# Kernel tuning notes

Hardware: AMD Instinct MI355X
Metric: run time of the kernel (lower is better)

The kernel has to match this reference:

```python
"""Hybrid bidirectional encoder block (1 layer) with parallel gated token mixers and a PEER channel mixer.

Per layer l:
  h    = RMSNorm(x)
  proj = h @ W_in            single combined projection, columns partitioned into
                             [HGRN2 q | HGRN2 i | HGRN2 f_fwd | HGRN2 f_bwd | HGRN2 out-gate |
                              conv B | conv C | conv h | memory-attn q | 3 merge gates]
  A: bidirectional HGRN2 (4 heads, state 128x128, chunkwise), group RMSNorm, swish output gate
  B: short gated conv  y = B * conv3(C * h), centred depthwise width-3
  M: 4-head cross-attention into 256 memory tokens (mem)
  each branch projected to D_MODEL, merged with per-channel sigmoid gates, one output projection
  x    = x + W_out(sum_n sigmoid(g_n) * W_n(branch_n))
  x    = x + PEER(RMSNorm(x))   8 heads, product keys 128x128 -> 16384 single-neuron experts
  y    = RMSNorm_final(x)
Inputs: x (BATCH, SEQ, D_MODEL), mem (BATCH, 256, D_MODEL), per-layer weights.
Output: (BATCH, SEQ, D_MODEL).
"""
import jax, jax.numpy as jnp
from jax import lax

D_MODEL = 1024
BATCH = 16
SEQ = 2048
DEPTH = 1

EPS = 1e-6
N_MEM = 256
BRANCH_WIDTH = 512
N_BRANCH = 3
HG_HEADS = 4
HG_DK = 128
HG_DV = 128
HG_WIDTH = HG_HEADS * HG_DV
HG_CHUNK = 64
SC_WIDTH = BRANCH_WIDTH
SC_KERNEL = 3
MX_HEADS = 4
MX_HD = 128
MX_WIDTH = MX_HEADS * MX_HD
IN_SPLITS = tuple(BRANCH_WIDTH * i for i in range(1, 10))
IN_COLS = 9 * BRANCH_WIDTH + N_BRANCH * D_MODEL
PEER_HEADS = 8
PEER_NKEYS = 128
PEER_N = PEER_NKEYS * PEER_NKEYS
PEER_DQ = 256
PEER_TOPK = 16
PEER_TOKEN_BLOCK = 128


def rms_norm(x, g):
    xf = x.astype(jnp.float32)
    y = xf * lax.rsqrt(jnp.mean(xf * xf, axis=-1, keepdims=True) + EPS)
    return (y * g.astype(jnp.float32)).astype(x.dtype)


def hgrn2_chunk_scan(q, k, v, log_f):
    """Forward-direction HGRN2 recurrence in chunkwise form (float32).
    S_t = diag(f_t) S_{t-1} + k_t v_t^T,  o_t = S_t^T q_t.
    q, k, log_f: (B, S, H, DK); v: (B, S, H, DV) -> (B, S, H, DV)."""
    B, S, H, _ = q.shape
    C = HG_CHUNK
    n = S // C
    to_chunks = lambda t: t.reshape(B, n, C, H, t.shape[-1]).transpose(0, 3, 1, 2, 4)
    q, k, v, log_f = map(to_chunks, (q, k, v, log_f))
    G = jnp.cumsum(log_f, axis=3)
    G_ref = G[:, :, :, C // 2 - 1:C // 2, :]
    q_r = q * jnp.exp(G - G_ref)
    k_r = k * jnp.exp(G_ref - G)
    scores = jnp.einsum('bhncd,bhnsd->bhncs', q_r, k_r)
    mask = jnp.tril(jnp.ones((C, C), dtype=bool))
    intra = jnp.einsum('bhncs,bhnse->bhnce', jnp.where(mask, scores, 0.0), v)
    G_last = G[:, :, :, -1:, :]
    dS = jnp.einsum('bhncd,bhnce->bhnde', k * jnp.exp(G_last - G), v)
    decay = jnp.exp(G_last[:, :, :, 0, :])

    def step(S_prev, inp):
        dS_c, dec_c = inp
        return dec_c[..., None] * S_prev + dS_c, S_prev

    S0 = jnp.zeros((B, H, q.shape[-1], v.shape[-1]), jnp.float32)
    _, S_start = lax.scan(step, S0, (jnp.moveaxis(dS, 2, 0), jnp.moveaxis(decay, 2, 0)))
    S_start = jnp.moveaxis(S_start, 0, 2)
    inter = jnp.einsum('bhncd,bhnde->bhnce', q * jnp.exp(G), S_start)
    o = intra + inter
    return o.transpose(0, 2, 3, 1, 4).reshape(B, S, H, v.shape[-1])


def hgrn2_direction(q, v, z, lb, reverse):
    """One scan direction with its own forget-gate logits z and lower bound lb."""
    B, S = z.shape[:2]
    zf = z.astype(jnp.float32)
    log_f = jnp.log(lb + (1.0 - lb) * jax.nn.sigmoid(zf))
    k = (1.0 - lb) * jax.nn.sigmoid(-zf)
    heads = lambda t: t.reshape(B, S, HG_HEADS, HG_DK)
    args = (heads(q), heads(k), v.reshape(B, S, HG_HEADS, HG_DV), heads(log_f))
    if reverse:
        args = tuple(jnp.flip(t, axis=1) for t in args)
    o = hgrn2_chunk_scan(*args)
    return jnp.flip(o, axis=1) if reverse else o


def token_mixers(h, mem, w_in, lb, hg_norm_g, sc_conv_w, mem_norm_g, w_mem_kv, w_branch, w_out):
    B, S, _ = h.shape
    proj = h @ w_in
    hq, hi, hf_fwd, hf_bwd, hg, sb, sc, sh, mq, gates = jnp.split(proj, IN_SPLITS, axis=-1)

    q = jax.nn.silu(hq.astype(jnp.float32))
    v = hi.astype(jnp.float32)
    o = hgrn2_direction(q, v, hf_fwd, lb[0], False) + hgrn2_direction(q, v, hf_bwd, lb[1], True)
    o = o * lax.rsqrt(jnp.mean(o * o, axis=-1, keepdims=True) + EPS)
    y_hg = (o.reshape(B, S, HG_WIDTH) * hg_norm_g.astype(jnp.float32)
            * jax.nn.silu(hg.astype(jnp.float32))).astype(h.dtype)

    u = sc * sh
    conv = lax.conv_general_dilated(u, sc_conv_w[:, None, :], window_strides=(1,), padding='SAME',
                                    dimension_numbers=('NWC', 'WIO', 'NWC'),
                                    feature_group_count=SC_WIDTH)
    y_sc = sb * conv

    m = rms_norm(mem, mem_norm_g)
    mk, mv = jnp.split(m @ w_mem_kv, 2, axis=-1)
    qh = mq.reshape(B, S, MX_HEADS, MX_HD)
    kh = mk.reshape(B, N_MEM, MX_HEADS, MX_HD)
    vh = mv.reshape(B, N_MEM, MX_HEADS, MX_HD)
    logits = jnp.einsum('bshd,bmhd->bhsm', qh, kh).astype(jnp.float32) * (MX_HD ** -0.5)
    p = jax.nn.softmax(logits, axis=-1).astype(h.dtype)
    y_mx = jnp.einsum('bhsm,bmhd->bshd', p, vh).reshape(B, S, MX_WIDTH)

    branches = jnp.stack([y_hg, y_sc, y_mx], axis=2)
    projected = jnp.einsum('bsnc,ncd->bsnd', branches, w_branch)
    gate = jax.nn.sigmoid(gates.reshape(B, S, N_BRANCH, D_MODEL))
    merged = jnp.sum(gate * projected, axis=2)
    return merged @ w_out


def peer(h, w_q, sub_keys, u, v):
    """Product-key retrieval over PEER_N single-neuron experts."""
    B, S, D = h.shape
    T = B * S
    hf = h.reshape(T, D)
    q = (hf @ w_q).reshape(T, PEER_HEADS, 2, PEER_DQ // 2).astype(jnp.float32)
    s = jnp.einsum('thpd,hpkd->thpk', q, sub_keys.astype(jnp.float32))
    top_s, top_i = lax.top_k(s, PEER_TOPK)
    cand_s = (top_s[:, :, 0, :, None] + top_s[:, :, 1, None, :]).reshape(T, PEER_HEADS, -1)
    cand_i = (top_i[:, :, 0, :, None] * PEER_NKEYS + top_i[:, :, 1, None, :]).reshape(T, PEER_HEADS, -1)
    best_s, best_pos = lax.top_k(cand_s, PEER_TOPK)
    expert_idx = jnp.take_along_axis(cand_i, best_pos, axis=-1)
    gate = jax.nn.softmax(best_s, axis=-1).astype(h.dtype)

    nb = T // PEER_TOKEN_BLOCK

    def block(args):
        xb, idxb, gb = args
        ub = jnp.take(u, idxb, axis=0)
        act = jax.nn.gelu(jnp.einsum('td,thkd->thk', xb, ub), approximate=False)
        vb = jnp.take(v, idxb, axis=0)
        return jnp.einsum('thk,thkd->td', gb * act, vb)

    out = lax.map(block, (hf.reshape(nb, PEER_TOKEN_BLOCK, D),
                          expert_idx.reshape(nb, PEER_TOKEN_BLOCK, PEER_HEADS, PEER_TOPK),
                          gate.reshape(nb, PEER_TOKEN_BLOCK, PEER_HEADS, PEER_TOPK)))
    return out.reshape(B, S, D)


def setup_inputs(seed: int = 0) -> dict:
    key = jax.random.key(seed)
    ks = jax.random.split(key, 20)
    f32 = jnp.float32
    nrm = lambda k, shape, scale: jax.random.normal(k, shape, f32) * scale
    gain = lambda k, shape: 1.0 + 0.05 * jax.random.normal(k, shape, f32)
    return {
        "x": nrm(ks[0], (BATCH, SEQ, D_MODEL), 1.0),
        "mem": nrm(ks[1], (BATCH, N_MEM, D_MODEL), 1.0),
        "norm_mix_g": gain(ks[2], (DEPTH, D_MODEL)),
        "w_in": nrm(ks[3], (DEPTH, D_MODEL, IN_COLS), D_MODEL ** -0.5),
        "hg_lb": nrm(ks[4], (DEPTH + 1, 2, HG_WIDTH), 0.1),
        "hg_norm_g": gain(ks[5], (DEPTH, HG_WIDTH)),
        "sc_conv_w": nrm(ks[6], (DEPTH, SC_KERNEL, SC_WIDTH), SC_KERNEL ** -0.5),
        "mem_norm_g": gain(ks[7], (DEPTH, D_MODEL)),
        "w_mem_kv": nrm(ks[8], (DEPTH, D_MODEL, 2 * MX_WIDTH), D_MODEL ** -0.5),
        "w_branch": nrm(ks[9], (DEPTH, N_BRANCH, BRANCH_WIDTH, D_MODEL), BRANCH_WIDTH ** -0.5),
        "w_out": nrm(ks[10], (DEPTH, D_MODEL, D_MODEL), D_MODEL ** -0.5),
        "norm_ffn_g": gain(ks[11], (DEPTH, D_MODEL)),
        "peer_w_q": nrm(ks[12], (DEPTH, D_MODEL, PEER_HEADS * PEER_DQ), D_MODEL ** -0.5),
        "peer_sub_keys": nrm(ks[13], (DEPTH, PEER_HEADS, 2, PEER_NKEYS, PEER_DQ // 2), (PEER_DQ // 2) ** -0.5),
        "peer_u": nrm(ks[14], (DEPTH, PEER_N, D_MODEL), D_MODEL ** -0.5),
        "peer_v": nrm(ks[15], (DEPTH, PEER_N, D_MODEL), D_MODEL ** -0.5),
        "final_norm_g": gain(ks[16], (D_MODEL,)),
    }


def reference(x, mem, norm_mix_g, w_in, hg_lb, hg_norm_g, sc_conv_w, mem_norm_g, w_mem_kv,
              w_branch, w_out, norm_ffn_g, peer_w_q, peer_sub_keys, peer_u, peer_v, final_norm_g):
    lb_table = jnp.cumsum(jax.nn.softmax(hg_lb.astype(jnp.float32), axis=0), axis=0)
    for l in range(DEPTH):
        h = rms_norm(x, norm_mix_g[l])
        x = x + token_mixers(h, mem, w_in[l], lb_table[l], hg_norm_g[l], sc_conv_w[l],
                             mem_norm_g[l], w_mem_kv[l], w_branch[l], w_out[l])
        h = rms_norm(x, norm_ffn_g[l])
        x = x + peer(h, peer_w_q[l], peer_sub_keys[l], peer_u[l], peer_v[l])
    return rms_norm(x, final_norm_g)
```

## Files before the change

### kernel.hip

```cpp
#include <hip/hip_runtime.h>
#include <cstdio>
#include <cstdint>

#ifndef MK_N_LAUNCHES
#define MK_N_LAUNCHES 1
#endif

#define LAS __attribute__((address_space(3)))
#define GAS __attribute__((address_space(1)))
typedef unsigned short bf16;
typedef short bf16x8 __attribute__((ext_vector_type(8)));
typedef short s16x4 __attribute__((ext_vector_type(4)));
typedef short v4i16_t __attribute__((ext_vector_type(4)));
typedef float f32x2 __attribute__((ext_vector_type(2)));
typedef float f32x4 __attribute__((ext_vector_type(4)));
typedef float f32x16 __attribute__((ext_vector_type(16)));
typedef unsigned u32x2 __attribute__((ext_vector_type(2)));
typedef unsigned u32x4 __attribute__((ext_vector_type(4)));
typedef __bf16 bf16x2_t __attribute__((ext_vector_type(2)));
typedef GAS unsigned gu32;
#define RLX_AGENT __ATOMIC_RELAXED, __HIP_MEMORY_SCOPE_AGENT
#define DI __device__ __forceinline__

constexpr int D_MODEL = 1024, BATCH = 16, SEQ = 2048, T_ALL = BATCH * SEQ;
constexpr int NGRP = 2, BG = BATCH / NGRP, TG = BG * SEQ;
constexpr int PC = 7680;
constexpr int C_HQ = 0, C_HI = 512, C_FF = 1024, C_FB = 1536, C_HG = 2048, C_SB = 2560, C_SC = 3072, C_SH = 3584, C_MQ = 4096, C_GATE = 4608;
constexpr int NMEM = 256, CHUNK = 64, NCHUNK = SEQ / CHUNK;
constexpr float EPS = 1e-6f;

constexpr size_t MiB = 1u << 20;
constexpr size_t WS_CTL = 0, CTL_ZERO_BYTES = 1 * MiB;
constexpr size_t WS_LB = 1 * MiB;
constexpr size_t WS_SSP = 2 * MiB;
constexpr size_t WS_DEC = 4 * MiB;
constexpr size_t WS_WIN = 5 * MiB, WS_WKV = 20 * MiB, WS_WBR = 22 * MiB, WS_WOUT = 25 * MiB, WS_WQ = 27 * MiB, WS_KBD = 31 * MiB;
constexpr size_t WS_MN = 32 * MiB, WS_KMEM = 40 * MiB, WS_VT = 44 * MiB;
constexpr size_t WS_XG = 48 * MiB;
constexpr size_t WS_YHG = 112 * MiB, WS_YSC = 128 * MiB, WS_YMX = 144 * MiB;
constexpr size_t WS_DS = 160 * MiB;
constexpr size_t WS_MACC = 160 * MiB;
constexpr size_t WS_MERGED = 224 * MiB;
constexpr size_t WS_PROJ = 256 * MiB;
constexpr size_t WS_U = 496 * MiB, WS_V = 504 * MiB;
constexpr size_t WS_Q = 176 * MiB;
constexpr size_t WS_S = 256 * MiB;
constexpr size_t WS_END = 512 * MiB;
constexpr size_t OUT_SST = 64 * MiB;

constexpr int LDS_BYTES = 160 * 1024;
constexpr int MISC_OFF = LDS_BYTES - 512;
constexpr int NWAVES = 8;

DI unsigned f2bf(float f) { unsigned u = __builtin_bit_cast(unsigned, f); return (u + 0x7fffu + ((u >> 16) & 1u)) >> 16; }
DI unsigned pk2(float lo, float hi) { return f2bf(lo) | (f2bf(hi) << 16); }
DI float bf2f(unsigned short b) { return __builtin_bit_cast(float, (unsigned)b << 16); }
DI float bflo(unsigned w) { return __builtin_bit_cast(float, w << 16); }
DI float bfhi(unsigned w) { return __builtin_bit_cast(float, w & 0xffff0000u); }
DI float wave_sum(float v) {
#pragma unroll
    for (int o = 1; o < 64; o <<= 1) v += __shfl_xor(v, o);
    return v;
}
DI unsigned cvtpk(float lo, float hi) { f32x2 v = {lo, hi}; bf16x2_t b = __builtin_convertvector(v, bf16x2_t); return __builtin_bit_cast(unsigned, b); }
template <int CTRL> DI unsigned dpp_u(unsigned v) { return (unsigned)__builtin_amdgcn_update_dpp(0, (int)v, CTRL, 0xF, 0xF, false); }
template <int CTRL> DI float dpp_f(float v) { return __builtin_bit_cast(float, __builtin_amdgcn_update_dpp(0, __builtin_bit_cast(int, v), CTRL, 0xF, 0xF, false)); }
DI float bperm_f(int addr, float v) { return __builtin_bit_cast(float, __builtin_amdgcn_ds_bpermute(addr, __builtin_bit_cast(int, v))); }
DI unsigned row_max16(unsigned m) { m = max(m, dpp_u<0xB1>(m)); m = max(m, dpp_u<0x4E>(m)); m = max(m, dpp_u<0x141>(m)); return max(m, dpp_u<0x140>(m)); }
DI float row_sum16(float v) { v += dpp_f<0xB1>(v); v += dpp_f<0x4E>(v); v += dpp_f<0x141>(v); return v + dpp_f<0x140>(v); }

DI float fast_sig(float z) { return __builtin_amdgcn_rcpf(1.0f + __builtin_amdgcn_exp2f(-1.4426950408889634f * z)); }
DI float sigmoidf_(float z) { return 1.0f / (1.0f + __expf(-z)); }

namespace pg8 {
constexpr int BM = 256, BK = 64, HALF = 128, HTB = HALF * BK * 2, STAGE_BYTES = 8 * HTB, NXCD = 8, WGM = 8;
__host__ __device__ __forceinline__ int lds_byte(int r, int c) { const int st = (r >> 4) * 2 + (c >> 5), rr = r & 15, cc = c & 31, ob = rr * 64 + cc * 2; return st * 1024 + (ob ^ (((ob >> 9) & 1) << 5)); }
__host__ __device__ __forceinline__ void stage_rc(int b, int& R, int& C) { const int st = b / 1024, sb = b % 1024, swz = sb ^ (((sb >> 9) & 1) << 5); R = (st >> 1) * 16 + swz / 64; C = (st & 1) * 32 + (swz % 64) / 2; }
__host__ __device__ __forceinline__ int perm32(int rho) { const int n = rho >> 4, i = rho & 15; return 8 * (i >> 2) + 4 * n + (i & 3); }

struct Unit { int pm, pn, z; };
struct Gemm { int lda, ldb, K; };

struct StaticOrder {
    int nM, nN, nwg, G, c;
    __device__ void init(int M, int N, int G_, int c_) { nM = M / BM; nN = N / BM; nwg = nM * nN; G = G_; c = c_; }
    __device__ bool tile(int i, Unit& u) const {
        const long L = (long)i * G + c; if (L >= nwg) return false;
        int wgid = (int)L; { const int q = nwg / NXCD, r = nwg % NXCD, xcd = wgid % NXCD, off = wgid / NXCD; wgid = (xcd < r ? xcd * (q + 1) : r * (q + 1) + (xcd - r) * q) + off; }
        const int nig = WGM * nN, gid = wgid / nig, fm = gid * WGM, gsz = (nM - fm) < WGM ? (nM - fm) : WGM;
        u.pm = fm + ((wgid % nig) % gsz); u.pn = (wgid % nig) / gsz; u.z = 0; return true;
    }
};

DI unsigned cvt_pk_bf16(float lo, float hi) { return cvtpk(lo, hi); }

template <class Epi, class Sched, bool ALIGN_EPI, bool SP2>
DI void gemm_phase(LAS unsigned char* lds, const Gemm g, const Sched& S, const Epi& E) {
    int tid_ = threadIdx.x; asm volatile("" : "+v"(tid_));
    const int tid = tid_, wid = __builtin_amdgcn_readfirstlane(tid >> 6), lane = tid & 63, wr = wid >> 2, wc = wid & 3, fr = lane & 15, fq = lane >> 4;
    int K_ = g.K; asm volatile("" : "+s"(K_));
    const int K = K_, nt = K / BK;
    unsigned voffA[2], voffB[2];
#pragma unroll
    for (int i = 0; i < 2; ++i) { int R, C; stage_rc(tid * 16 + i * 8192, R, C); const int Rb = Epi::PERM ? ((R & ~31) + perm32(R & 31)) : R;
        voffA[i] = (unsigned)(R * g.lda + C) * 2u; voffB[i] = (unsigned)(Rb * g.ldb + C) * 2u; }
    const size_t kstep = (size_t)(BK * 2);
    const size_t hA = (size_t)HALF * g.lda * 2, hB = (size_t)HALF * g.ldb * 2;
    const unsigned ldsw = (unsigned)wid * 1024u;
    const int aoff = lds_byte(wr * 64 + fr, fq * 8), boff = lds_byte(wc * 32 + fr, fq * 8);
#define PG8_SA(b, h) (((b) * 2 + (h)) * HTB)
#define PG8_SB(b, h) ((4 + (b) * 2 + (h)) * HTB)
#define PG8_STAGE(bufoff, gbase, voff) do { _Pragma("unroll") for (int _i = 0; _i < 2; ++_i) \
        __builtin_amdgcn_global_load_lds((const unsigned*)((const char*)(gbase) + (voff)[_i]), (LAS unsigned*)(lds + (bufoff) + ldsw + _i * 8192), 16, 0, 0); } while (0)
#define PG8_LDA(dst, b, h) do { _Pragma("unroll") for (int m = 0; m < 4; ++m) _Pragma("unroll") for (int k = 0; k < 2; ++k) dst[m][k] = *(const LAS bf16x8*)(lds + PG8_SA(b, h) + aoff + m * 2048 + k * 1024); } while (0)
#define PG8_LDB(dst, b, h) do { _Pragma("unroll") for (int n = 0; n < 2; ++n) _Pragma("unroll") for (int k = 0; k < 2; ++k) dst[n][k] = *(const LAS bf16x8*)(lds + PG8_SB(b, h) + boff + n * 2048 + k * 1024); } while (0)
#define PG8_MMA(ai, bj, At, Bt) do { __builtin_amdgcn_s_setprio(1); _Pragma("unroll") for (int m = 0; m < 4; ++m) _Pragma("unroll") for (int n = 0; n < 2; ++n) _Pragma("unroll") for (int k = 0; k < 2; ++k) \
        acc[ai][bj][m][n] = __builtin_amdgcn_mfma_f32_16x16x32_bf16(Bt[n][k], At[m][k], acc[ai][bj][m][n], 0, 0, 0); __builtin_amdgcn_s_setprio(0); } while (0)
#define PG8_WAIT_V(n) asm volatile("s_waitcnt vmcnt(" #n ")" ::: "memory")
#define PG8_WAIT_L(n) asm volatile("s_waitcnt lgkmcnt(" #n ")" ::: "memory")
#define PG8_BAR __builtin_amdgcn_s_barrier()
#define PG8_SCHED __builtin_amdgcn_sched_barrier(0)
    Unit cur, nxt; int ui = 0;
    if (!S.next(0, cur)) return;
    f32x4 acc[2][2][4][2];
#pragma unroll
    for (int a = 0; a < 2; ++a)
#pragma unroll
        for (int b = 0; b < 2; ++b)
#pragma unroll
            for (int m = 0; m < 4; ++m)
#pragma unroll
                for (int n = 0; n < 2; ++n) acc[a][b][m][n] = (f32x4){0.f, 0.f, 0.f, 0.f};
    bf16x8 At[4][2], B0[2][2], B1[2][2];
    const char* cA = S.a_base(cur); const char* cB = S.b_base(cur);
    if constexpr (SP2) {
        PG8_STAGE(PG8_SB(0, 0), cB, voffB); PG8_STAGE(PG8_SB(0, 1), cB + hB, voffB); PG8_STAGE(PG8_SA(0, 0), cA, voffA); PG8_STAGE(PG8_SA(0, 1), cA + hA, voffA);
        if (wr == 1) PG8_BAR;
        PG8_WAIT_V(2); PG8_BAR;
        PG8_STAGE(PG8_SB(1, 0), cB + kstep, voffB); PG8_STAGE(PG8_SA(1, 0), cA + kstep, voffA); PG8_STAGE(PG8_SB(1, 1), cB + hB + kstep, voffB);
        PG8_WAIT_V(6); PG8_BAR;
    } else {
        PG8_STAGE(PG8_SB(0, 0), cB, voffB); PG8_STAGE(PG8_SA(0, 0), cA, voffA); PG8_STAGE(PG8_SB(0, 1), cB + hB, voffB); PG8_STAGE(PG8_SA(0, 1), cA + hA, voffA);
        if (wr == 1) PG8_BAR;
        PG8_WAIT_V(4); PG8_BAR;
        PG8_STAGE(PG8_SB(1, 0), cB + kstep, voffB); PG8_STAGE(PG8_SA(1, 0), cA + kstep, voffA); PG8_STAGE(PG8_SB(1, 1), cB + hB + kstep, voffB);
        PG8_WAIT_V(6); PG8_BAR;
    }
    for (;;) {
        const bool has_next = S.next(ui + 1, nxt);
        const char* nA = has_next ? S.a_base(nxt) : cA; const char* nB = has_next ? S.b_base(nxt) : cB;
        for (int t = 0; t < nt; t += 2) {
            const bool last = (t == nt - 2);
            const char* a1 = cA + (size_t)(t + 1) * kstep;
            const char* a2 = last ? nA : cA + (size_t)(t + 2) * kstep; const char* b2 = last ? nB : cB + (size_t)(t + 2) * kstep;
            const char* a3 = a2 + kstep; const char* b3 = b2 + kstep;
            if constexpr (SP2) {
            PG8_LDB(B0, 0, 0); PG8_LDB(B1, 0, 1); PG8_SCHED; PG8_LDA(At, 0, 0); PG8_STAGE(PG8_SA(1, 1), a1 + hA, voffA);
            PG8_WAIT_V(8); PG8_WAIT_L(0); PG8_BAR; PG8_MMA(0, 0, At, B0); PG8_MMA(0, 1, At, B1); PG8_BAR; PG8_SCHED;
            PG8_LDA(At, 0, 1); PG8_STAGE(PG8_SB(0, 0), b2, voffB); PG8_STAGE(PG8_SB(0, 1), b2 + hB, voffB); PG8_STAGE(PG8_SA(0, 0), a2, voffA);
            PG8_WAIT_V(8); PG8_WAIT_L(0); PG8_BAR; PG8_MMA(1, 0, At, B0); PG8_MMA(1, 1, At, B1); PG8_BAR; PG8_SCHED;
            PG8_LDB(B0, 1, 0); PG8_LDB(B1, 1, 1); PG8_SCHED; PG8_LDA(At, 1, 0); PG8_STAGE(PG8_SA(0, 1), a2 + hA, voffA);
            PG8_WAIT_V(8); PG8_WAIT_L(0); PG8_BAR; PG8_MMA(0, 0, At, B0); PG8_MMA(0, 1, At, B1); PG8_BAR; PG8_SCHED;
            PG8_LDA(At, 1, 1); PG8_STAGE(PG8_SB(1, 0), b3, voffB); PG8_STAGE(PG8_SB(1, 1), b3 + hB, voffB); PG8_STAGE(PG8_SA(1, 0), a3, voffA);
            PG8_WAIT_V(8); PG8_WAIT_L(0); PG8_BAR; PG8_MMA(1, 0, At, B0); PG8_MMA(1, 1, At, B1); PG8_BAR; PG8_SCHED;
            } else {
            PG8_LDB(B0, 0, 0); PG8_SCHED; PG8_LDA(At, 0, 0); PG8_STAGE(PG8_SA(1, 1), a1 + hA, voffA);
            PG8_WAIT_L(8); PG8_BAR; PG8_WAIT_L(0); PG8_MMA(0, 0, At, B0); PG8_BAR; PG8_SCHED;
            PG8_LDB(B1, 0, 1); PG8_STAGE(PG8_SB(0, 0), b2, voffB);
            PG8_BAR; PG8_WAIT_L(0); PG8_MMA(0, 1, At, B1); PG8_BAR;
            PG8_LDA(At, 0, 1); PG8_STAGE(PG8_SA(0, 0), a2, voffA);
            PG8_BAR; PG8_WAIT_L(0); PG8_MMA(1, 0, At, B0); PG8_BAR; PG8_SCHED;
            PG8_STAGE(PG8_SB(0, 1), b2 + hB, voffB);
            PG8_WAIT_V(6); PG8_BAR; PG8_MMA(1, 1, At, B1); PG8_BAR;
            PG8_LDB(B0, 1, 0); PG8_SCHED; PG8_LDA(At, 1, 0); PG8_STAGE(PG8_SA(0, 1), a2 + hA, voffA);
            PG8_WAIT_L(8); PG8_BAR; PG8_WAIT_L(0); PG8_MMA(0, 0, At, B0); PG8_BAR; PG8_SCHED;
            PG8_LDB(B1, 1, 1); PG8_STAGE(PG8_SB(1, 0), b3, voffB);
            PG8_BAR; PG8_WAIT_L(0); PG8_MMA(0, 1, At, B1); PG8_BAR;
            PG8_LDA(At, 1, 1); PG8_STAGE(PG8_SA(1, 0), a3, voffA);
            PG8_BAR; PG8_WAIT_L(0); PG8_MMA(1, 0, At, B0); PG8_BAR; PG8_SCHED;
            PG8_STAGE(PG8_SB(1, 1), b3 + hB, voffB);
            PG8_WAIT_V(6); PG8_BAR; PG8_MMA(1, 1, At, B1); PG8_BAR;
            }
        }
        if constexpr (ALIGN_EPI) { if (wr == 0) PG8_BAR; }
        E(acc, cur, wr, wc, fr, fq);
        if (!has_next) break;
#pragma unroll
        for (int a = 0; a < 2; ++a)
#pragma unroll
            for (int b = 0; b < 2; ++b)
#pragma unroll
                for (int m = 0; m < 4; ++m)
#pragma unroll
                    for (int n = 0; n < 2; ++n) acc[a][b][m][n] = (f32x4){0.f, 0.f, 0.f, 0.f};
        cur = nxt; cA = nA; cB = nB; ++ui;
        if constexpr (ALIGN_EPI) { if (wr == 1) PG8_BAR; }
    }
    PG8_WAIT_V(0);
    if constexpr (!ALIGN_EPI) { if (wr == 0) PG8_BAR; }
    PG8_BAR;
#undef PG8_SA
#undef PG8_SB
#undef PG8_STAGE
#undef PG8_LDA
#undef PG8_LDB
#undef PG8_MMA
#undef PG8_WAIT_V
#undef PG8_WAIT_L
#undef PG8_BAR
#undef PG8_SCHED
}
}

namespace pg8 {
struct PlainOrder : StaticOrder {
    const char* A; const char* Bt; size_t a_tile, b_tile;
    __device__ bool next(int i, Unit& u) const { return tile(i, u); }
    DI const char* a_base(const Unit& u) const { return A + (size_t)u.pm * a_tile; }
    DI const char* b_base(const Unit& u) const { return Bt + (size_t)u.pn * b_tile; }
};
struct InOrder : StaticOrder {
    const char* H; const char* Win; const char* Mn; const char* Wkv; int n_extra;
    __device__ bool next(int i, Unit& u) const {
        const long L = (long)i * G + c;
        if (L >= (long)nwg + n_extra) return false;
        Unit t; t.pm = 0; t.pn = 0; t.z = 0;
        const bool main_tile = L < nwg;
        if (main_tile) (void)tile(i, t);
        const int e = (int)(L - nwg);
        const int pm1 = e >> 1, pn1 = e & 1, pm2 = (e - 32) >> 4, pn2 = (e - 32) & 15; const bool k1 = e < 32;
        u.pm = main_tile ? t.pm : (k1 ? pm1 : pm2); u.pn = main_tile ? t.pn : (k1 ? pn1 : pn2); u.z = main_tile ? 0 : (k1 ? 1 : 2);
        return true;
    }
    DI const char* a_base(const Unit& u) const { const long d1 = Mn - H, d2 = (Wkv + (size_t)512 * 1024 * 2) - H; return H + ((u.z == 1) ? d1 : 0L) + ((u.z == 2) ? d2 : 0L) + (size_t)u.pm * (256 * 1024 * 2); }
    DI const char* b_base(const Unit& u) const { const long d1 = Wkv - Win, d2 = Mn - Win; return Win + ((u.z == 1) ? d1 : 0L) + ((u.z == 2) ? d2 : 0L) + (size_t)u.pn * (256 * 1024 * 2); }
};
struct EpiIn {
    static constexpr bool PERM = true;
    bf16* proj; bf16* kmem; bf16* vt;
    DI void operator()(const f32x4 (&acc)[2][2][4][2], const Unit& u, int wr, int wc, int fr, int fq) const {
        const long dk = kmem - proj, dv = vt - proj; bf16* O = proj + ((u.z == 1) ? dk : 0L) + ((u.z == 2) ? dv : 0L); const int ldc = PC + ((u.z == 1) ? 512 - PC : 0) + ((u.z == 2) ? BATCH * NMEM - PC : 0);
        const int row0 = u.pm * BM + wr * 64 + fr, col0 = u.pn * BM + wc * 32 + 8 * fq;
#pragma unroll
        for (int ai = 0; ai < 2; ++ai)
#pragma unroll
            for (int m = 0; m < 4; ++m) { bf16* rowp = O + (size_t)(row0 + ai * HALF + m * 16) * ldc + col0;
#pragma unroll
                for (int bj = 0; bj < 2; ++bj) { const f32x4 v0 = acc[ai][bj][m][0], v1 = acc[ai][bj][m][1];
                    u32x4 w; w.x = cvt_pk_bf16(v0[0], v0[1]); w.y = cvt_pk_bf16(v0[2], v0[3]); w.z = cvt_pk_bf16(v1[0], v1[1]); w.w = cvt_pk_bf16(v1[2], v1[3]);
                    *(u32x4*)(rowp + bj * HALF) = w; } }
    }
};
struct BranchOrder : StaticOrder {
    const char* Y; const char* Wb;
    __device__ bool next(int i, Unit& u) const { if (!tile(i / 3, u)) return false; u.z = i % 3; return true; }
    DI const char* a_base(const Unit& u) const { return Y + (size_t)u.z * (16 * MiB) + (size_t)u.pm * (256 * 512 * 2); }
    DI const char* b_base(const Unit& u) const { return Wb + (size_t)u.z * (1024 * 512 * 2) + (size_t)u.pn * (256 * 512 * 2); }
};
struct ScoreOrder : StaticOrder {
    const char* Q; const char* Kbd;
    __device__ bool next(int i, Unit& u) const { return tile(i, u); }
    DI const char* a_base(const Unit& u) const { return Q + (size_t)u.pm * (256 * 2048 * 2) + (size_t)u.pn * 512; }
    DI const char* b_base(const Unit& u) const { return Kbd + (size_t)u.pn * (256 * 256 * 2); }
};

struct EpiBf16 {
    static constexpr bool PERM = true;
    bf16* O; int ldc;
    DI void operator()(const f32x4 (&acc)[2][2][4][2], const Unit& u, int wr, int wc, int fr, int fq) const {
        const int row0 = u.pm * BM + wr * 64 + fr, col0 = u.pn * BM + wc * 32 + 8 * fq;
#pragma unroll
        for (int ai = 0; ai < 2; ++ai)
#pragma unroll
            for (int m = 0; m < 4; ++m) { bf16* rowp = O + (size_t)(row0 + ai * HALF + m * 16) * ldc + col0;
#pragma unroll
                for (int bj = 0; bj < 2; ++bj) { const f32x4 v0 = acc[ai][bj][m][0], v1 = acc[ai][bj][m][1];
                    u32x4 w; w.x = cvt_pk_bf16(v0[0], v0[1]); w.y = cvt_pk_bf16(v0[2], v0[3]); w.z = cvt_pk_bf16(v1[0], v1[1]); w.w = cvt_pk_bf16(v1[2], v1[3]);
                    *(u32x4*)(rowp + bj * HALF) = w; } }
    }
};
struct EpiQ {
    static constexpr bool PERM = true;
    bf16* O; int ldc; const float* ssp;
    DI void operator()(const f32x4 (&acc)[2][2][4][2], const Unit& u, int wr, int wc, int fr, int fq) const {
        const int row0 = u.pm * BM + wr * 64 + fr, col0 = u.pn * BM + wc * 32 + 8 * fq;
#pragma unroll
        for (int ai = 0; ai < 2; ++ai)
#pragma unroll
            for (int m = 0; m < 4; ++m) { const int row = row0 + ai * HALF + m * 16; const f32x4* sp = (const f32x4*)(ssp + (size_t)row * 16);
                const f32x4 s0 = sp[0], s1 = sp[1], s2 = sp[2], s3 = sp[3];
                const float ss = ((s0[0] + s0[1]) + (s0[2] + s0[3])) + ((s1[0] + s1[1]) + (s1[2] + s1[3])) + ((s2[0] + s2[1]) + (s2[2] + s2[3])) + ((s3[0] + s3[1]) + (s3[2] + s3[3]));
                const float rs = 1.0f / sqrtf(ss * (1.0f / 1024.0f) + EPS);
                bf16* rowp = O + (size_t)row * ldc + col0;
#pragma unroll
                for (int bj = 0; bj < 2; ++bj) { const f32x4 v0 = acc[ai][bj][m][0] * rs, v1 = acc[ai][bj][m][1] * rs;
                    u32x4 w; w.x = cvt_pk_bf16(v0[0], v0[1]); w.y = cvt_pk_bf16(v0[2], v0[3]); w.z = cvt_pk_bf16(v1[0], v1[1]); w.w = cvt_pk_bf16(v1[2], v1[3]);
                    *(u32x4*)(rowp + bj * HALF) = w; }
                asm volatile("" ::: "memory"); }
    }
};
struct EpiF32 {
    static constexpr bool PERM = false;
    float* C; int ldc;
    DI void operator()(const f32x4 (&acc)[2][2][4][2], const Unit& u, int wr, int wc, int fr, int fq) const {
        const int row0 = u.pm * BM + wr * 64 + fr, col0 = u.pn * BM + wc * 32 + 4 * fq;
#pragma unroll
        for (int ai = 0; ai < 2; ++ai)
#pragma unroll
            for (int m = 0; m < 4; ++m) { float* rowp = C + (size_t)(row0 + ai * HALF + m * 16) * ldc + col0;
#pragma unroll
                for (int bj = 0; bj < 2; ++bj)
#pragma unroll
                    for (int n = 0; n < 2; ++n) *(f32x4*)(rowp + bj * HALF + n * 16) = acc[ai][bj][m][n]; }
    }
};
struct EpiBranch {
    static constexpr bool PERM = true;
    const bf16* proj; bf16* gbuf; bf16* merged;
    DI void operator()(const f32x4 (&acc)[2][2][4][2], const Unit& u, int wr, int wc, int fr, int fq) const {
        const int row0 = u.pm * BM + wr * 64 + fr, col0 = u.pn * BM + wc * 32 + 8 * fq;
#pragma unroll
        for (int ai = 0; ai < 2; ++ai)
#pragma unroll
            for (int m = 0; m < 4; ++m) { const int row = row0 + ai * HALF + m * 16;
#pragma unroll
                for (int bj = 0; bj < 2; ++bj) { const int col = col0 + bj * HALF;
                    const u32x4 gw = *(const u32x4*)(proj + (size_t)row * PC + C_GATE + u.z * 1024 + col);
                    f32x4 v0 = acc[ai][bj][m][0], v1 = acc[ai][bj][m][1];
                    v0[0] *= fast_sig(bflo(gw.x)); v0[1] *= fast_sig(bfhi(gw.x)); v0[2] *= fast_sig(bflo(gw.y)); v0[3] *= fast_sig(bfhi(gw.y));
                    v1[0] *= fast_sig(bflo(gw.z)); v1[1] *= fast_sig(bfhi(gw.z)); v1[2] *= fast_sig(bflo(gw.w)); v1[3] *= fast_sig(bfhi(gw.w));
                    const size_t off = (size_t)row * 1024 + col;
                    if (u.z == 2) { const u32x4 p0 = *(const u32x4*)(gbuf + off), p1 = *(const u32x4*)(gbuf + (size_t)TG * 1024 + off);
                        v0[0] += bflo(p0.x) + bflo(p1.x); v0[1] += bfhi(p0.x) + bfhi(p1.x); v0[2] += bflo(p0.y) + bflo(p1.y); v0[3] += bfhi(p0.y) + bfhi(p1.y);
                        v1[0] += bflo(p0.z) + bflo(p1.z); v1[1] += bfhi(p0.z) + bfhi(p1.z); v1[2] += bflo(p0.w) + bflo(p1.w); v1[3] += bfhi(p0.w) + bfhi(p1.w); }
                    u32x4 w; w.x = cvt_pk_bf16(v0[0], v0[1]); w.y = cvt_pk_bf16(v0[2], v0[3]); w.z = cvt_pk_bf16(v1[0], v1[1]); w.w = cvt_pk_bf16(v1[2], v1[3]);
                    *(u32x4*)((u.z == 2 ? merged : gbuf + (size_t)u.z * TG * 1024) + off) = w; }
                asm volatile("" ::: "memory"); }
    }
};
struct EpiOut {
    static constexpr bool PERM = true;
    const float* x; float* x1; bf16* xg; const float* gffn; float* ssp;
    DI void operator()(const f32x4 (&acc)[2][2][4][2], const Unit& u, int wr, int wc, int fr, int fq) const {
        const int row0 = u.pm * BM + wr * 64 + fr, col0 = u.pn * BM + wc * 32 + 8 * fq;
        f32x4 g0[2], g1[2];
#pragma unroll
        for (int bj = 0; bj < 2; ++bj) { g0[bj] = *(const f32x4*)(gffn + col0 + bj * HALF); g1[bj] = *(const f32x4*)(gffn + col0 + bj * HALF + 4); }
#pragma unroll
        for (int ai = 0; ai < 2; ++ai)
#pragma unroll
            for (int m = 0; m < 4; ++m) { const int row = row0 + ai * HALF + m * 16; float ss = 0.f;
#pragma unroll
                for (int bj = 0; bj < 2; ++bj) { const size_t off = (size_t)row * 1024 + col0 + bj * HALF;
                    const f32x4 v0 = acc[ai][bj][m][0] + *(const f32x4*)(x + off), v1 = acc[ai][bj][m][1] + *(const f32x4*)(x + off + 4);
                    *(f32x4*)(x1 + off) = v0; *(f32x4*)(x1 + off + 4) = v1;
                    ss += (v0[0] * v0[0] + v0[1] * v0[1]) + (v0[2] * v0[2] + v0[3] * v0[3]) + (v1[0] * v1[0] + v1[1] * v1[1]) + (v1[2] * v1[2] + v1[3] * v1[3]);
                    const f32x4 a = v0 * g0[bj], b = v1 * g1[bj];
                    u32x4 w; w.x = cvt_pk_bf16(a[0], a[1]); w.y = cvt_pk_bf16(a[2], a[3]); w.z = cvt_pk_bf16(b[0], b[1]); w.w = cvt_pk_bf16(b[2], b[3]);
                    *(u32x4*)(xg + off) = w; }
                ss += __shfl_xor(ss, 16); ss += __shfl_xor(ss, 32);
                if (fq == 0) ssp[(size_t)row * 16 + u.pn * 4 + wc] = ss;
                asm volatile("" ::: "memory"); }
    }
};
}

#define XB_TMO      128
#define XB_XCNT(j)  (256  + 64 * (j))
#define XB_XSUB(j)  (1280 + 64 * (j))
#define XB_XGEN(j)  (2304 + 64 * (j))
#define XB_TOP      3328
#define XB_TOPGEN   3392
#define XCD_BAR_WORDS 3456
#define XB_SPIN_CAP (1u << 18)
constexpr int CW_BAR = 4096;

DI unsigned xb_ld(unsigned* p)              { return __hip_atomic_load(p, __ATOMIC_RELAXED, __HIP_MEMORY_SCOPE_AGENT); }
DI unsigned xb_add(unsigned* p, unsigned v) { return __hip_atomic_fetch_add(p, v, __ATOMIC_RELAXED, __HIP_MEMORY_SCOPE_AGENT); }
DI unsigned xb_xcc_id() { return (unsigned)__builtin_amdgcn_s_getreg((3 << 11) | 20) & 0xFu; }
#define XB_SPIN(cond, bar) do { unsigned _sp = 0; while (cond) { __builtin_amdgcn_s_sleep(1); \
    if ((++_sp & 255u) == 0u) { if (xb_ld(&(bar)[XB_TMO])) break; if (_sp > XB_SPIN_CAP) { atomicAdd(&(bar)[XB_TMO], 1u); break; } } } } while (0)

struct XcdBarrier { unsigned* bar; unsigned x; volatile LAS unsigned* st; };

DI XcdBarrier xcd_barrier_post(unsigned* bar, volatile LAS unsigned* st) {
    XcdBarrier b; b.bar = bar; b.x = xb_xcc_id(); b.st = st;
    if (threadIdx.x == 0) (void)xb_add(&bar[XB_XCNT(b.x)], 1u);
    return b;
}
DI void xcd_barrier_complete(unsigned* bar, unsigned x, unsigned& nloc, unsigned& nx) {
    const unsigned G = gridDim.x * gridDim.y * gridDim.z;
    unsigned sum, cnt, mine, sp = 0u;
    for (;;) {
        sum = 0u; cnt = 0u; mine = 0u;
#pragma unroll
        for (unsigned j = 0; j < 16; ++j) { const unsigned c = xb_ld(&bar[XB_XCNT(j)]); sum += c; cnt += (c > 0u) ? 1u : 0u; mine = (j == x) ? c : mine; }
        if (sum == G) break;
        __builtin_amdgcn_s_sleep(1);
        if ((++sp & 255u) == 0u) { if (xb_ld(&bar[XB_TMO])) break; if (sp > XB_SPIN_CAP) { atomicAdd(&bar[XB_TMO], 1u); break; } }
    }
    nloc = mine > 0u ? mine : 1u; nx = cnt > 0u ? cnt : 1u;
}
DI void xcd_barrier(const XcdBarrier& b) {
    asm volatile("s_waitcnt vmcnt(0)" ::: "memory");
    __syncthreads();
    if (threadIdx.x == 0) {
        unsigned* bar = b.bar;
        __builtin_amdgcn_s_waitcnt(0);
        unsigned nloc = b.st[0], nx = b.st[1];
        if (nloc == 0u) { xcd_barrier_complete(bar, b.x, nloc, nx); b.st[0] = nloc; b.st[1] = nx; }
        const unsigned old = xb_add(&bar[XB_XSUB(b.x)], 1u);
        const unsigned gen = old / nloc;
        if (old + 1u == (gen + 1u) * nloc) {
            __builtin_amdgcn_fence(__ATOMIC_RELEASE, "agent");
            asm volatile("s_waitcnt vmcnt(0)" ::: "memory");
            const unsigned og = xb_add(&bar[XB_TOP], 1u);
            const unsigned tg = og / nx;
            if (og + 1u == (tg + 1u) * nx) xb_add(&bar[XB_TOPGEN], 1u);
            else XB_SPIN(xb_ld(&bar[XB_TOPGEN]) == tg, bar);
            __builtin_amdgcn_fence(__ATOMIC_ACQUIRE, "agent");
            xb_add(&bar[XB_XGEN(b.x)], 1u);
            asm volatile("s_waitcnt vmcnt(0)" ::: "memory");
        } else {
            XB_SPIN(xb_ld(&bar[XB_XGEN(b.x)]) == gen, bar);
            __builtin_amdgcn_fence(__ATOMIC_ACQUIRE, "agent");
            asm volatile("s_waitcnt vmcnt(0)" ::: "memory");
        }
    }
    __syncthreads();
}

struct Frame {
    LAS unsigned char* lds;
    int tid, lane, wave;
    DI void refresh() { int t = threadIdx.x; asm volatile("" : "+v"(t)); tid = t; lane = t & 63; wave = __builtin_amdgcn_readfirstlane(t >> 6); }
    int vcu, G;
    const float *x, *mem, *norm_mix_g, *w_in, *hg_lb, *hg_norm_g, *sc_conv_w, *mem_norm_g, *w_mem_kv, *w_branch, *w_out, *norm_ffn_g, *peer_w_q, *peer_sub_keys, *peer_u, *peer_v, *final_norm_g;
    float* out; unsigned char* ws;
};

DI void p0_transpose_item(const float* W, int K, int N, bf16* WT, LAS float* scr, int item, int lane) {
    const int nblk = N / 32, kb = item / nblk, nb = item % nblk, k0 = 64 * kb, n0 = 32 * nb;
#pragma unroll 8
    for (int i = 0; i < 32; ++i) { const int kk = 2 * i + (lane >> 5); scr[kk * 33 + (lane & 31)] = W[(size_t)(k0 + kk) * N + n0 + (lane & 31)]; }
    asm volatile("s_waitcnt lgkmcnt(0)" ::: "memory");
    const int c = lane & 7;
#pragma unroll
    for (int j = 0; j < 4; ++j) { const int n = (lane >> 3) + 8 * j; const LAS float* s = scr + (8 * c) * 33 + n;
        u32x4 o; o.x = pk2(s[0 * 33], s[1 * 33]); o.y = pk2(s[2 * 33], s[3 * 33]); o.z = pk2(s[4 * 33], s[5 * 33]); o.w = pk2(s[6 * 33], s[7 * 33]);
        *(u32x4*)(WT + (size_t)(n0 + n) * K + k0 + 8 * c) = o; }
    asm volatile("s_waitcnt lgkmcnt(0)" ::: "memory");
}
DI void rms_row_to_bf16(const float* xrow, const float* g, bf16* orow, int lane) {
    const f32x4* xr = (const f32x4*)xrow + lane; const f32x4* gr = (const f32x4*)g + lane;
    f32x4 v[4]; float s = 0.f;
#pragma unroll
    for (int j = 0; j < 4; ++j) { v[j] = xr[64 * j]; s += (v[j].x * v[j].x + v[j].y * v[j].y) + (v[j].z * v[j].z + v[j].w * v[j].w); }
    const float rstd = 1.0f / sqrtf(wave_sum(s) * (1.f / 1024.f) + EPS);
    unsigned long long* o8 = (unsigned long long*)orow + lane;
#pragma unroll
    for (int j = 0; j < 4; ++j) { const f32x4 gg = gr[64 * j]; const f32x4 y = v[j] * rstd * gg;
        o8[64 * j] = (unsigned long long)pk2(y.x, y.y) | ((unsigned long long)pk2(y.z, y.w) << 32); }
}
DI void p0_prologue(Frame& F) {
    F.refresh();
    LAS float* scr = (LAS float*)(F.lds + F.wave * 16384);
    const int gw = F.vcu * NWAVES + F.wave, NGW = F.G * NWAVES;
    unsigned char* ws = F.ws;
    constexpr int I_IN = (1024 / 64) * (PC / 32), I_KV = (1024 / 64) * (1024 / 32), I_BR = (512 / 64) * (1024 / 32), I_OUT = (1024 / 64) * (1024 / 32), I_Q = (1024 / 64) * (2048 / 32);
    constexpr int NITEMS = I_IN + I_KV + 3 * I_BR + I_OUT + I_Q;
    for (int it = gw; it < NITEMS; it += NGW) {
        int r = it;
        if (r < I_IN) { p0_transpose_item(F.w_in, 1024, PC, (bf16*)(ws + WS_WIN), scr, r, F.lane); continue; } r -= I_IN;
        if (r < I_KV) { p0_transpose_item(F.w_mem_kv, 1024, 1024, (bf16*)(ws + WS_WKV), scr, r, F.lane); continue; } r -= I_KV;
        if (r < 3 * I_BR) { const int n = r / I_BR; p0_transpose_item(F.w_branch + (size_t)n * 512 * 1024, 512, 1024, (bf16*)(ws + WS_WBR) + (size_t)n * 1024 * 512, scr, r % I_BR, F.lane); continue; } r -= 3 * I_BR;
        if (r < I_OUT) { p0_transpose_item(F.w_out, 1024, 1024, (bf16*)(ws + WS_WOUT), scr, r, F.lane); continue; } r -= I_OUT;
        p0_transpose_item(F.peer_w_q, 1024, 2048, (bf16*)(ws + WS_WQ), scr, r, F.lane);
    }
    const int gt = F.vcu * 512 + F.tid, NGT = F.G * 512;
    for (int it = gt; it < 8 * 256 * 32; it += NGT) {
        const int c8 = it & 31, row = (it >> 5) & 255, h = it >> 13, p = row >> 7, key = row & 127;
        u32x4 o = (u32x4){0u, 0u, 0u, 0u};
        if ((c8 >> 4) == p) { const float* s = F.peer_sub_keys + (((size_t)(h * 2 + p) * 128 + key) * 128 + (c8 & 15) * 8);
            const f32x4 a = *(const f32x4*)s, b = *(const f32x4*)(s + 4); o.x = pk2(a.x, a.y); o.y = pk2(a.z, a.w); o.z = pk2(b.x, b.y); o.w = pk2(b.z, b.w); }
        *(u32x4*)((bf16*)(ws + WS_KBD) + ((size_t)(h * 256 + row) * 256 + c8 * 8)) = o;
    }
    for (int it = gt; it < 1024; it += NGT) { const float a0 = F.hg_lb[it], a1 = F.hg_lb[1024 + it]; const float m = fmaxf(a0, a1); const float e0 = __expf(a0 - m), e1 = __expf(a1 - m);
        ((float*)(ws + WS_LB))[it] = e0 / (e0 + e1); }
    for (int m = gw; m < BATCH * NMEM; m += NGW) rms_row_to_bf16(F.mem + (size_t)m * 1024, F.mem_norm_g, (bf16*)(ws + WS_MN) + (size_t)m * 1024, F.lane);
    for (int m = gw; m < T_ALL; m += NGW) rms_row_to_bf16(F.x + (size_t)m * 1024, F.norm_mix_g, (bf16*)(ws + WS_XG) + (size_t)m * 1024, F.lane);
}

DI s16x4 tr16(const LAS unsigned char* p) { return __builtin_bit_cast(s16x4, __builtin_amdgcn_ds_read_tr16_b64_v4i16((LAS v4i16_t*)p)); }
DI bf16x8 cat8(s16x4 lo, s16x4 hi) { return __builtin_shufflevector(lo, hi, 0, 1, 2, 3, 4, 5, 6, 7); }
#define MFMA32(a, b, c) __builtin_amdgcn_mfma_f32_32x32x16_bf16((a), (b), (c), 0, 0, 0)
DI int crow(int reg, int h) { return (reg & 3) + 8 * (reg >> 2) + 4 * h; }
DI bf16x8 pack8(const f32x16& x, int s) {
    u32x4 p; p.x = cvtpk(x[8 * s], x[8 * s + 1]); p.y = cvtpk(x[8 * s + 2], x[8 * s + 3]); p.z = cvtpk(x[8 * s + 4], x[8 * s + 5]); p.w = cvtpk(x[8 * s + 6], x[8 * s + 7]);
    return __builtin_bit_cast(bf16x8, p);
}
constexpr int TS = 272;

DI void stage_tile(LAS unsigned char* tile, const bf16* src, int tid) {
#pragma unroll
    for (int i = 0; i < 2; ++i) { const int id = tid + 512 * i, c = id >> 4, ch = id & 15;
        *(LAS u32x4*)(tile + c * TS + ch * 16) = *(const u32x4*)(src + (size_t)c * PC + ch * 8); }
}
DI float touch_tile(const bf16* src, int i128) { return *(const float*)(src + (size_t)(i128 >> 1) * PC + (i128 & 1) * 64); }
DI void gate8(const LAS unsigned char* zt, int dp, int ts, f32x2 lb, f32x2 (&L)[8], f32x2 (&kk)[8], f32x2 (&lf)[8]) {
    f32x2 run = (f32x2){0.f, 0.f}; const f32x2 oml = 1.0f - lb;
#pragma unroll
    for (int i = 0; i < 8; ++i) { const unsigned w = *(const LAS unsigned*)(zt + (8 * ts + i) * TS + 4 * dp);
        const f32x2 sg = (f32x2){fast_sig(bflo(w)), fast_sig(bfhi(w))}; const f32x2 f = lb + oml * sg;
        lf[i] = (f32x2){__builtin_amdgcn_logf(f.x), __builtin_amdgcn_logf(f.y)}; kk[i] = oml * (1.0f - sg); run += lf[i]; L[i] = run; }
}
DI f32x2 exp2x2(f32x2 v) { return (f32x2){__builtin_amdgcn_exp2f(v.x), __builtin_amdgcn_exp2f(v.y)}; }
struct SliceSums { f32x2 offf, offb, glf, glb, greff, grefb; };
DI SliceSums slice_sums(const LAS float* tot, int dp, int ts) {
    SliceSums r; f32x2 tf[8], tb[8];
#pragma unroll
    for (int j = 0; j < 8; ++j) { tf[j] = *(const LAS f32x2*)(tot + j * 128 + 2 * dp); tb[j] = *(const LAS f32x2*)(tot + (8 + j) * 128 + 2 * dp); }
    r.offf = (f32x2){0.f, 0.f}; r.offb = (f32x2){0.f, 0.f};
#pragma unroll
    for (int j = 0; j < 8; ++j) { if (j < ts) r.offf += tf[j]; if (j > ts) r.offb += tb[j]; }
    r.greff = (tf[0] + tf[1]) + (tf[2] + tf[3]); r.glf = r.greff + ((tf[4] + tf[5]) + (tf[6] + tf[7]));
    r.grefb = (tb[4] + tb[5]) + (tb[6] + tb[7]); r.glb = r.grefb + ((tb[0] + tb[1]) + (tb[2] + tb[3]));
    return r;
}

DI void hgrn_a_item(Frame& F, int item, bool has_next) {
    F.refresh();
    constexpr int T_V = 0, T_KF = 17408, T_KB = 34816, TOT = 52224;
    LAS unsigned char* lds = F.lds;
    const int n = item & 31, h = (item >> 5) & 3, b = item >> 7;
    const bf16* proj = (const bf16*)(F.ws + WS_PROJ) + ((size_t)b * SEQ + n * CHUNK) * PC;
    const int tid = F.tid, dp = tid & 63, ts = F.wave;
    const float* lbp = (const float*)(F.ws + WS_LB);
    const f32x2 lbf = *(const f32x2*)(lbp + h * 128 + 2 * dp), lbb = *(const f32x2*)(lbp + 512 + h * 128 + 2 * dp);
    stage_tile(lds + T_V, proj + C_HI + h * 128, tid); stage_tile(lds + T_KF, proj + C_FF + h * 128, tid); stage_tile(lds + T_KB, proj + C_FB + h * 128, tid);
    float tch = 0.f;
    if (has_next) { const bf16* pn = proj + (size_t)CHUNK * PC + h * 128; const int i128 = tid & 127, wsel = tid >> 7; tch = touch_tile(pn + (wsel == 0 ? C_HI : wsel == 1 ? C_FF : C_FB), i128); }
    __syncthreads();
    f32x2 Lf[8], kf[8], lff[8], Lb[8], kb[8], lfb[8];
    gate8(lds + T_KF, dp, ts, lbf, Lf, kf, lff);
    gate8(lds + T_KB, dp, ts, lbb, Lb, kb, lfb);
    LAS float* tot = (LAS float*)(lds + TOT);
    *(LAS f32x2*)(tot + ts * 128 + 2 * dp) = Lf[7]; *(LAS f32x2*)(tot + (8 + ts) * 128 + 2 * dp) = Lb[7];
    asm volatile("" :: "v"(tch));
    __syncthreads();
    const SliceSums ss = slice_sums(tot, dp, ts);
    const f32x2 tbq = Lb[7];
#pragma unroll
    for (int i = 0; i < 8; ++i) { const int c = 8 * ts + i;
        const f32x2 G = ss.offf + Lf[i]; const f32x2 kd = kf[i] * exp2x2(ss.glf - G);
        const f32x2 Gb = ss.offb + (tbq - Lb[i] + lfb[i]); const f32x2 kdb = kb[i] * exp2x2(ss.glb - Gb);
        *(LAS unsigned*)(lds + T_KF + c * TS + 4 * dp) = cvtpk(kd.x, kd.y); *(LAS unsigned*)(lds + T_KB + c * TS + 4 * dp) = cvtpk(kdb.x, kdb.y); }
    if (ts == 0) { float* dec = (float*)(F.ws + WS_DEC) + (size_t)item * 256; *(f32x2*)(dec + 2 * dp) = exp2x2(ss.glf); *(f32x2*)(dec + 128 + 2 * dp) = exp2x2(ss.glb); }
    __syncthreads();
    const int w = F.wave, lane = F.lane, r = lane & 31, hh = lane >> 5, blk = (lane >> 4) & 1, q = (lane & 15) >> 2, p = lane & 3;
    const int dt = w >> 1, et0 = (w & 1) * 2;
#pragma unroll
    for (int dir = 0; dir < 2; ++dir) { const int TK = dir ? T_KB : T_KF;
#pragma unroll
        for (int e2 = 0; e2 < 2; ++e2) { const int et = et0 + e2; f32x16 acc;
#pragma unroll
            for (int i = 0; i < 16; ++i) acc[i] = 0.f;
#pragma unroll
            for (int ks = 0; ks < 4; ++ks) {
                const LAS unsigned char* ap = lds + TK + (16 * ks + 8 * hh + q) * TS + (32 * dt + 16 * blk + 4 * p) * 2;
                const LAS unsigned char* bp = lds + T_V + (16 * ks + 8 * hh + q) * TS + (32 * et + 16 * blk + 4 * p) * 2;
                const bf16x8 a = cat8(tr16(ap), tr16(ap + 4 * TS)), bq = cat8(tr16(bp), tr16(bp + 4 * TS));
                acc = MFMA32(a, bq, acc); }
            bf16* dsb = (bf16*)(F.ws + WS_DS) + ((size_t)(item * 2 + dir) * 128 + 32 * et + r) * 128 + 32 * dt + 4 * hh;
#pragma unroll
            for (int g4 = 0; g4 < 4; ++g4) { u32x2 wv; wv.x = cvtpk(acc[4 * g4], acc[4 * g4 + 1]); wv.y = cvtpk(acc[4 * g4 + 2], acc[4 * g4 + 3]); *(u32x2*)(dsb + 8 * g4) = wv; } } }
    __syncthreads();
}

DI void hgrn_scan(Frame& F) {
    F.refresh();
    const bf16* dS = (const bf16*)(F.ws + WS_DS); bf16* Sst = (bf16*)((unsigned char*)F.out + OUT_SST); const float* dec = (const float*)(F.ws + WS_DEC);
    const int gt = F.vcu * 512 + F.tid, NGT = F.G * 512;
    for (int id = gt; id < BG * 4 * 2 * 128 * 32; id += NGT) {
        const int d4 = id & 31, e = (id >> 5) & 127, dir = (id >> 12) & 1, bh = id >> 13;
        f32x4 S = (f32x4){0.f, 0.f, 0.f, 0.f};
#pragma unroll 4
        for (int s = 0; s < 32; ++s) { const int n = dir ? 31 - s : s, item = bh * 32 + n;
            const size_t off = ((size_t)(item * 2 + dir) * 128 + e) * 128 + d4 * 4;
            u32x2 o; o.x = cvtpk(S.x, S.y); o.y = cvtpk(S.z, S.w); *(u32x2*)(Sst + off) = o;
            const f32x4 dc = *(const f32x4*)(dec + (size_t)(item * 2 + dir) * 128 + d4 * 4);
            const u32x2 wv = *(const u32x2*)(dS + off);
            S.x = dc.x * S.x + bflo(wv.x); S.y = dc.y * S.y + bfhi(wv.x); S.z = dc.z * S.z + bflo(wv.y); S.w = dc.w * S.w + bfhi(wv.y); }
    }
}

DI void hgrn_c_item(Frame& F, int item, bool has_next) {
    F.refresh();
    constexpr int T_QRF = 0, T_KRF = 17408, T_QGF = 34816, T_QRB = 52224, T_KRB = 69632, T_QGB = 87040, T_V = 104448, TOT = 121856, O_OFF = 0, OS = 132;
    LAS unsigned char* lds = F.lds;
    const int n = item & 31, h = (item >> 5) & 3, b = item >> 7;
    const size_t row0 = (size_t)b * SEQ + n * CHUNK;
    const bf16* proj = (const bf16*)(F.ws + WS_PROJ) + row0 * PC;
    const int tid = F.tid, dp = tid & 63, ts = F.wave;
    const float* lbp = (const float*)(F.ws + WS_LB);
    const f32x2 lbf = *(const f32x2*)(lbp + h * 128 + 2 * dp), lbb = *(const f32x2*)(lbp + 512 + h * 128 + 2 * dp);
    stage_tile(lds + T_V, proj + C_HI + h * 128, tid); stage_tile(lds + T_KRF, proj + C_FF + h * 128, tid); stage_tile(lds + T_KRB, proj + C_FB + h * 128, tid); stage_tile(lds + T_QRF, proj + C_HQ + h * 128, tid);
    float tch = 0.f, tch2 = 0.f;
    if (has_next) { const bf16* pn = proj + (size_t)CHUNK * PC + h * 128; const int i128 = tid & 127, wsel = tid >> 7; tch = touch_tile(pn + (wsel == 0 ? C_HI : wsel == 1 ? C_FF : wsel == 2 ? C_FB : C_HQ), i128);
        tch2 = *(const float*)((const unsigned char*)F.out + OUT_SST + (size_t)(item + 1) * 65536 + (size_t)tid * 128); }
    __syncthreads();
    f32x2 qv[8];
#pragma unroll
    for (int i = 0; i < 8; ++i) { const unsigned w = *(const LAS unsigned*)(lds + T_QRF + (8 * ts + i) * TS + 4 * dp); const float z0 = bflo(w), z1 = bfhi(w); qv[i] = (f32x2){z0 * fast_sig(z0), z1 * fast_sig(z1)}; }
    f32x2 Lf[8], kf[8], lff[8], Lb[8], kb[8], lfb[8];
    gate8(lds + T_KRF, dp, ts, lbf, Lf, kf, lff);
    gate8(lds + T_KRB, dp, ts, lbb, Lb, kb, lfb);
    LAS float* tot = (LAS float*)(lds + TOT);
    *(LAS f32x2*)(tot + ts * 128 + 2 * dp) = Lf[7]; *(LAS f32x2*)(tot + (8 + ts) * 128 + 2 * dp) = Lb[7];
    asm volatile("" :: "v"(tch), "v"(tch2));
    __syncthreads();
    {
        const SliceSums ss = slice_sums(tot, dp, ts);
        const f32x2 tbq = Lb[7];
#pragma unroll
        for (int i = 0; i < 8; ++i) { const int c = 8 * ts + i; const int o = c * TS + 4 * dp;
            const f32x2 G = ss.offf + Lf[i]; const f32x2 x = G - ss.greff;
            const f32x2 qr = qv[i] * exp2x2(x), kr = kf[i] * exp2x2(-x), qg = qv[i] * exp2x2(G);
            *(LAS unsigned*)(lds + T_QRF + o) = cvtpk(qr.x, qr.y); *(LAS unsigned*)(lds + T_KRF + o) = cvtpk(kr.x, kr.y); *(LAS unsigned*)(lds + T_QGF + o) = cvtpk(qg.x, qg.y);
            const f32x2 Gb = ss.offb + (tbq - Lb[i] + lfb[i]); const f32x2 xb = Gb - ss.grefb;
            const f32x2 qrb = qv[i] * exp2x2(xb), krb = kb[i] * exp2x2(-xb), qgb = qv[i] * exp2x2(Gb);
            *(LAS unsigned*)(lds + T_QRB + o) = cvtpk(qrb.x, qrb.y); *(LAS unsigned*)(lds + T_KRB + o) = cvtpk(krb.x, krb.y); *(LAS unsigned*)(lds + T_QGB + o) = cvtpk(qgb.x, qgb.y); }
    }
    __syncthreads();
    const int w = F.wave, lane = F.lane, r = lane & 31, hh = lane >> 5, blk = (lane >> 4) & 1, q = (lane & 15) >> 2, p = lane & 3;
    const int ct = w >> 2, et = w & 3;
    const bf16* Sst = (const bf16*)((const unsigned char*)F.out + OUT_SST);
    f32x16 o;
#pragma unroll
    for (int i = 0; i < 16; ++i) o[i] = 0.f;
#pragma unroll
    for (int dir = 0; dir < 2; ++dir) { const int TQR = dir ? T_QRB : T_QRF, TKR = dir ? T_KRB : T_KRF, TQG = dir ? T_QGB : T_QGF;
#pragma unroll
        for (int st = 0; st < 2; ++st) {
            if (dir == 0 ? (st > ct) : (st < ct)) continue;
            f32x16 X;
#pragma unroll
            for (int i = 0; i < 16; ++i) X[i] = 0.f;
#pragma unroll
            for (int ks = 0; ks < 8; ++ks) { const bf16x8 a = *(const LAS bf16x8*)(lds + TKR + (32 * st + r) * TS + (16 * ks + 8 * hh) * 2), bq = *(const LAS bf16x8*)(lds + TQR + (32 * ct + r) * TS + (16 * ks + 8 * hh) * 2);
                X = MFMA32(a, bq, X); }
            const int cc = 32 * ct + r;
#pragma unroll
            for (int i = 0; i < 16; ++i) { const int s = 32 * st + crow(i, hh); const bool keep = dir == 0 ? (s <= cc) : (s >= cc); X[i] = keep ? X[i] : 0.f; }
#pragma unroll
            for (int s2 = 0; s2 < 2; ++s2) { const bf16x8 xs = pack8(X, s2);
                const LAS unsigned char* vp = lds + T_V + (32 * st + 16 * s2 + 4 * hh + q) * TS + (32 * et + 16 * blk + 4 * p) * 2;
                const bf16x8 pb = cat8(tr16(vp), tr16(vp + 8 * TS));
                o = MFMA32(xs, pb, o); }
        }
        const bf16* sp = Sst + ((size_t)(item * 2 + dir) * 128 + 32 * et + r) * 128 + 8 * hh;
#pragma unroll
        for (int ks = 0; ks < 8; ++ks) { const bf16x8 a = *(const LAS bf16x8*)(lds + TQG + (32 * ct + r) * TS + (16 * ks + 8 * hh) * 2); const bf16x8 bq = *(const bf16x8*)(sp + 16 * ks);
            o = MFMA32(a, bq, o); }
    }
    unsigned hw[8];
#pragma unroll
    for (int k = 0; k < 8; ++k) hw[k] = *(const unsigned*)(proj + (size_t)(8 * w + k) * PC + C_HG + h * 128 + 2 * lane);
    __syncthreads();
    LAS float* O = (LAS float*)(lds + O_OFF);
#pragma unroll
    for (int i = 0; i < 16; ++i) O[(32 * ct + crow(i, hh)) * OS + 32 * et + r] = o[i];
    __syncthreads();
    const f32x2 gn = *(const f32x2*)(F.hg_norm_g + h * 128 + 2 * lane);
    bf16* yhg = (bf16*)(F.ws + WS_YHG);
    const int a16 = (lane ^ 16) << 2, a32 = (lane ^ 32) << 2;
#pragma unroll
    for (int k = 0; k < 8; ++k) { const int c = 8 * w + k; const f32x2 v = *(const LAS f32x2*)(O + c * OS + 2 * lane);
        float ss = row_sum16(v.x * v.x + v.y * v.y); ss += bperm_f(a16, ss); ss += bperm_f(a32, ss);
        const float rstd = __builtin_amdgcn_rsqf(ss * (1.0f / 128.0f) + EPS);
        const float z0 = bflo(hw[k]), z1 = bfhi(hw[k]);
        const float y0 = v.x * rstd * gn.x * (z0 * fast_sig(z0)), y1 = v.y * rstd * gn.y * (z1 * fast_sig(z1));
        *(unsigned*)(yhg + (row0 + c) * 512 + h * 128 + 2 * lane) = cvtpk(y0, y1); }
    __syncthreads();
}

DI void attn_item(Frame& F, int g, int item) {
    F.refresh();
    constexpr int KS = 272, VS = 528, K_OFF = 0, V_OFF = 69632;
    LAS unsigned char* lds = F.lds;
    const int qb = item & 7, h = (item >> 3) & 3, b = item >> 5, bglob = g * BG + b;
    const bf16* Km = (const bf16*)(F.ws + WS_KMEM) + (size_t)bglob * 256 * 512 + h * 128;
    const bf16* VT = (const bf16*)(F.ws + WS_VT) + (size_t)(h * 128) * 4096 + bglob * 256;
    const int tid = F.tid;
#pragma unroll
    for (int i = 0; i < 8; ++i) { const int id = tid + 512 * i, key = id >> 4, ch = id & 15;
        *(LAS u32x4*)(lds + K_OFF + key * KS + ch * 16) = *(const u32x4*)(Km + (size_t)key * 512 + ch * 8); }
#pragma unroll
    for (int i = 0; i < 8; ++i) { const int id = tid + 512 * i, e = id >> 5, ch = id & 31;
        *(LAS u32x4*)(lds + V_OFF + e * VS + ch * 16) = *(const u32x4*)(VT + (size_t)e * 4096 + ch * 8); }
    __syncthreads();
    const int w = F.wave, lane = F.lane, r = lane & 31, hh = lane >> 5;
    const size_t qrow0 = (size_t)b * SEQ + qb * 256 + w * 32;
    const bf16* proj = (const bf16*)(F.ws + WS_PROJ);
    bf16x8 qf[8];
#pragma unroll
    for (int ks = 0; ks < 8; ++ks) qf[ks] = *(const bf16x8*)(proj + (qrow0 + r) * PC + C_MQ + h * 128 + 16 * ks + 8 * hh);
    const float scale = 0.08838834764831845f;
    float m_run = -INFINITY, l_run = 0.f;
#pragma unroll 1
    for (int kt = 0; kt < 8; ++kt) {
        f32x16 X;
#pragma unroll
        for (int i = 0; i < 16; ++i) X[i] = 0.f;
#pragma unroll
        for (int ks = 0; ks < 8; ++ks) { const bf16x8 a = *(const LAS bf16x8*)(lds + K_OFF + (32 * kt + r) * KS + (16 * ks + 8 * hh) * 2); X = MFMA32(a, qf[ks], X); }
        float tm = X[0];
#pragma unroll
        for (int i = 1; i < 16; ++i) tm = fmaxf(tm, X[i]);
        tm *= scale;
        const float mn = fmaxf(m_run, tm); float ls = 0.f;
#pragma unroll
        for (int i = 0; i < 16; ++i) ls += __expf(X[i] * scale - mn);
        l_run = l_run * __expf(m_run - mn) + ls; m_run = mn;
    }
    { const float mo = __shfl_xor(m_run, 32), lo = __shfl_xor(l_run, 32); const float m = fmaxf(m_run, mo);
      l_run = l_run * __expf(m_run - m) + lo * __expf(mo - m); m_run = m; }
    const float inv_l = 1.0f / l_run;
    f32x16 O[4];
#pragma unroll
    for (int e = 0; e < 4; ++e)
#pragma unroll
        for (int i = 0; i < 16; ++i) O[e][i] = 0.f;
#pragma unroll 1
    for (int kt = 0; kt < 8; ++kt) {
        f32x16 X;
#pragma unroll
        for (int i = 0; i < 16; ++i) X[i] = 0.f;
#pragma unroll
        for (int ks = 0; ks < 8; ++ks) { const bf16x8 a = *(const LAS bf16x8*)(lds + K_OFF + (32 * kt + r) * KS + (16 * ks + 8 * hh) * 2); X = MFMA32(a, qf[ks], X); }
#pragma unroll
        for (int i = 0; i < 16; ++i) X[i] = __expf(X[i] * scale - m_run) * inv_l;
#pragma unroll
        for (int s2 = 0; s2 < 2; ++s2) { const bf16x8 xs = pack8(X, s2);
#pragma unroll
            for (int e = 0; e < 4; ++e) { const LAS unsigned char* vp = lds + V_OFF + (32 * e + r) * VS + (32 * kt + 16 * s2 + 4 * hh) * 2;
                const bf16x8 pb = cat8(*(const LAS s16x4*)vp, *(const LAS s16x4*)(vp + 16));
                O[e] = MFMA32(xs, pb, O[e]); } }
    }
    bf16* ymx = (bf16*)(F.ws + WS_YMX);
#pragma unroll
    for (int e = 0; e < 4; ++e)
#pragma unroll
        for (int i = 0; i < 16; ++i) ymx[(qrow0 + crow(i, hh)) * 512 + h * 128 + 32 * e + r] = (bf16)f2bf(O[e][i]);
    __syncthreads();
}

DI void conv_phase(Frame& F) {
    F.refresh();
    const bf16* proj = (const bf16*)(F.ws + WS_PROJ); bf16* ysc = (bf16*)(F.ws + WS_YSC); const float* cw = F.sc_conv_w;
    const int gt = F.vcu * 512 + F.tid, NGT = F.G * 512;
    for (int id = gt; id < TG * 64; id += NGT) {
        const int c8 = id & 63, t = id >> 6, ts = t & (SEQ - 1);
        const bf16* pr = proj + (size_t)t * PC + c8 * 8;
        const u32x4 z4 = (u32x4){0u, 0u, 0u, 0u};
        const u32x4 sb = *(const u32x4*)(pr + C_SB), c1 = *(const u32x4*)(pr + C_SC), h1 = *(const u32x4*)(pr + C_SH);
        const u32x4 c0 = ts > 0 ? *(const u32x4*)(pr - PC + C_SC) : z4, h0 = ts > 0 ? *(const u32x4*)(pr - PC + C_SH) : z4;
        const u32x4 c2 = ts < SEQ - 1 ? *(const u32x4*)(pr + PC + C_SC) : z4, h2 = ts < SEQ - 1 ? *(const u32x4*)(pr + PC + C_SH) : z4;
        const f32x4 wa0 = *(const f32x4*)(cw + c8 * 8), wa1 = *(const f32x4*)(cw + c8 * 8 + 4), wb0 = *(const f32x4*)(cw + 512 + c8 * 8), wb1 = *(const f32x4*)(cw + 512 + c8 * 8 + 4),
                    wc0 = *(const f32x4*)(cw + 1024 + c8 * 8), wc1 = *(const f32x4*)(cw + 1024 + c8 * 8 + 4);
        float y[8];
#pragma unroll
        for (int k = 0; k < 4; ++k) {
            const float w0l = k < 2 ? wa0[2 * k] : wa1[2 * k - 4], w0h = k < 2 ? wa0[2 * k + 1] : wa1[2 * k - 3];
            const float w1l = k < 2 ? wb0[2 * k] : wb1[2 * k - 4], w1h = k < 2 ? wb0[2 * k + 1] : wb1[2 * k - 3];
            const float w2l = k < 2 ? wc0[2 * k] : wc1[2 * k - 4], w2h = k < 2 ? wc0[2 * k + 1] : wc1[2 * k - 3];
            y[2 * k]     = bflo(sb[k]) * (w0l * (bflo(c0[k]) * bflo(h0[k])) + w1l * (bflo(c1[k]) * bflo(h1[k])) + w2l * (bflo(c2[k]) * bflo(h2[k])));
            y[2 * k + 1] = bfhi(sb[k]) * (w0h * (bfhi(c0[k]) * bfhi(h0[k])) + w1h * (bfhi(c1[k]) * bfhi(h1[k])) + w2h * (bfhi(c2[k]) * bfhi(h2[k]))); }
        u32x4 o; o.x = cvtpk(y[0], y[1]); o.y = cvtpk(y[2], y[3]); o.z = cvtpk(y[4], y[5]); o.w = cvtpk(y[6], y[7]);
        *(u32x4*)(ysc + (size_t)t * 512 + c8 * 8) = o;
    }
}

DI unsigned ord_key(float v, int idx) { unsigned u = __builtin_bit_cast(unsigned, v); u ^= (u >> 31) ? 0xFFFFFFFFu : 0x80000000u; return (u & 0xFFFFFF80u) | (unsigned)(127 - idx); }
DI float key_val(unsigned k) { unsigned u = k & 0xFFFFFF80u; u = (u & 0x80000000u) ? (u ^ 0x80000000u) : ~u; return __builtin_bit_cast(float, u); }
DI float dot2bf(unsigned a, unsigned b, float c) { return __builtin_amdgcn_fdot2_f32_bf16(__builtin_bit_cast(bf16x2_t, a), __builtin_bit_cast(bf16x2_t, b), c, false); }
DI float dot8(const u32x4& a, const u32x4& b, float c) { c = dot2bf(a.x, b.x, c); c = dot2bf(a.y, b.y, c); c = dot2bf(a.z, b.z, c); return dot2bf(a.w, b.w, c); }
__host__ __device__ constexpr int cand_off(int i) { return i == 0 ? 0 : i == 1 ? 16 : i == 2 ? 24 : i == 3 ? 29 : i == 4 ? 33 : i == 5 ? 36 : i == 6 ? 38 : i == 7 ? 40 : 34 + i; }
__host__ __device__ constexpr int cand_i(int c) { return c < 16 ? 0 : c < 24 ? 1 : c < 29 ? 2 : c < 33 ? 3 : c < 36 ? 4 : c < 38 ? 5 : c < 40 ? 6 : c < 42 ? 7 : c - 34; }
__host__ __device__ constexpr int cand_pos(int c) { return cand_i(c) * 16 + (c - cand_off(cand_i(c))); }

#define PEER_CE(i, j) do { const unsigned hi_ = max(k[i], k[j]), lo_ = min(k[i], k[j]); k[i] = hi_; k[j] = lo_; } while (0)
DI void peer_topk_first(const float* srow, LAS float* ssc, LAS int* six, int lane) {
    const int gq = lane >> 4, li = lane & 15;
    const float* sl = srow + (gq >> 1) * 256 + (gq & 1) * 128 + li * 8;
    f32x4 nva = *(const f32x4*)sl, nvb = *(const f32x4*)(sl + 4);
#pragma unroll 1
    for (int hp = 0; hp < 4; ++hp) {
        const f32x4 va = nva, vb = nvb;
        if (hp < 3) { nva = *(const f32x4*)(sl + 512 * (hp + 1)); nvb = *(const f32x4*)(sl + 512 * (hp + 1) + 4); }
        unsigned k[8];
        k[0] = ord_key(va.x, li * 8 + 0); k[1] = ord_key(va.y, li * 8 + 1); k[2] = ord_key(va.z, li * 8 + 2); k[3] = ord_key(va.w, li * 8 + 3);
        k[4] = ord_key(vb.x, li * 8 + 4); k[5] = ord_key(vb.y, li * 8 + 5); k[6] = ord_key(vb.z, li * 8 + 6); k[7] = ord_key(vb.w, li * 8 + 7);
        PEER_CE(0, 1); PEER_CE(2, 3); PEER_CE(4, 5); PEER_CE(6, 7); PEER_CE(0, 2); PEER_CE(1, 3); PEER_CE(4, 6); PEER_CE(5, 7); PEER_CE(1, 2); PEER_CE(5, 6);
        PEER_CE(0, 4); PEER_CE(1, 5); PEER_CE(2, 6); PEER_CE(3, 7); PEER_CE(2, 4); PEER_CE(3, 5); PEER_CE(1, 2); PEER_CE(3, 4); PEER_CE(5, 6);
        unsigned mine = 0u;
#pragma unroll
        for (int rd = 0; rd < 16; ++rd) {
            const unsigned m = row_max16(k[0]);
            mine = (li == rd) ? m : mine;
            const bool wn = (k[0] == m);
            k[0] = wn ? k[1] : k[0]; k[1] = wn ? k[2] : k[1]; k[2] = wn ? k[3] : k[2]; k[3] = wn ? k[4] : k[3];
            k[4] = wn ? k[5] : k[4]; k[5] = wn ? k[6] : k[5]; k[6] = wn ? k[7] : k[6]; k[7] = wn ? 0u : k[7];
        }
        const int o = ((2 * hp + (gq >> 1)) * 2 + (gq & 1)) * 16 + li;
        ssc[o] = key_val(mine); six[o] = 127 - (int)(mine & 127u);
    }
}
DI void peer_topk_second(const LAS float* ssc, const LAS int* six, LAS int* widx, LAS float* wgate, int lane, int emask, int hd_lo, int hd_hi) {
    const int grp = lane >> 4, li = lane & 15;
    const int ri = li <= 1 ? 0 : li <= 8 ? li - 1 : 8, j0 = li == 1 ? 8 : 0;
    const int L = li <= 2 ? 8 : li == 3 ? 5 : li == 4 ? 4 : li == 5 ? 3 : li <= 8 ? 2 : li == 9 ? 8 : 0;
    const bool tail = li >= 9;
    const unsigned tag0 = tail ? 255u - 128u : 255u - (unsigned)(16 * ri + j0), tstep = tail ? 16u : 1u;
#pragma unroll 1
    for (int hd0 = hd_lo; hd0 < hd_hi; hd0 += 4) {
        const int hd = hd0 + grp;
        const LAS float* A = ssc + (hd * 2) * 16; const LAS float* B = A + 16;
        const LAS float* xp = tail ? A + 8 : B + j0;
        const float y = tail ? B[0] : A[ri];
        const f32x4 x0 = *(const LAS f32x4*)xp, x1 = *(const LAS f32x4*)(xp + 4);
        unsigned k[8];
#pragma unroll
        for (int jj = 0; jj < 8; ++jj) { const float v = (jj < 4 ? x0[jj & 3] : x1[jj & 3]) + y; unsigned u = __builtin_bit_cast(unsigned, v); u ^= (u >> 31) ? 0xFFFFFFFFu : 0x80000000u;
            k[jj] = jj < L ? ((u & 0xFFFFFF00u) | (tag0 - (unsigned)jj * tstep)) : 0u; }
        unsigned mine = 0u;
#pragma unroll
        for (int rd = 0; rd < 16; ++rd) {
            const unsigned m = row_max16(k[0]);
            mine = (li == rd) ? m : mine;
            const bool wn = (k[0] == m);
            k[0] = wn ? k[1] : k[0]; k[1] = wn ? k[2] : k[1]; k[2] = wn ? k[3] : k[2]; k[3] = wn ? k[4] : k[3];
            k[4] = wn ? k[5] : k[4]; k[5] = wn ? k[6] : k[5]; k[6] = wn ? k[7] : k[6]; k[7] = wn ? 0u : k[7];
        }
        const int tg_ = 255 - (int)(mine & 255u), ci = tg_ >> 4, cj = tg_ & 15;
        const float cs = A[ci] + B[cj];
        const int ia = six[(hd * 2) * 16 + ci], ib = six[(hd * 2 + 1) * 16 + cj];
        float mx = cs; mx = fmaxf(mx, dpp_f<0xB1>(mx)); mx = fmaxf(mx, dpp_f<0x4E>(mx)); mx = fmaxf(mx, dpp_f<0x141>(mx)); mx = fmaxf(mx, dpp_f<0x140>(mx));
        const float ev = __builtin_amdgcn_exp2f((cs - mx) * 1.4426950408889634f);
        const float sum = row_sum16(ev);
        if (hd < hd_hi) { widx[hd * 16 + li] = ((ia * 128 + ib) & emask) * 512  ; wgate[hd * 16 + li] = ev * __builtin_amdgcn_rcpf(sum); }
    }
}
#undef PEER_CE

constexpr float PEER_QSTEP = 0.35f;
constexpr float PEER_U_SCALE = 32.0f / PEER_QSTEP;
constexpr float PEER_UF4_SCALE = 64.0f;
constexpr float PEER_H4_SCALE = 2.0f;
#ifndef PROBE_SKIP
#define PROBE_SKIP 0
#endif
#define PSKIP(b) ((PROBE_SKIP >> (b)) & 1 && dry)
#ifndef PROBE_NODMA
#define PROBE_NODMA 0
#endif
#ifndef PROBE_EMASK
#define PROBE_EMASK 16383
#endif
#ifndef PEER_VARIANT
#define PEER_VARIANT 0
#endif
#ifndef PEER_R
#define PEER_R 16
#endif
#if PEER_R == 32
#define PEER_RM4 28
#elif PEER_R == 16
#define PEER_RM4 12
#elif PEER_R == 64
#define PEER_RM4 60
#endif
constexpr int PEER_NPROD = 2, PEER_NCONS = 8 - PEER_NPROD, PEER_CPP = PEER_NCONS / PEER_NPROD;
constexpr int PEER_NQ = 2 * PEER_NCONS;
#ifndef PEER_HP
#define PEER_HP 0
#endif
constexpr int PEER_SLOT_BYTES = 3072;
constexpr int PEER_FLAG_OFF = PEER_NQ * PEER_SLOT_BYTES, PEER_PRIV_OFF = PEER_FLAG_OFF + 64, PEER_PRIV_BYTES = 2560, PEER_RING_OFF = 53248;
static_assert(PEER_PRIV_OFF + PEER_NCONS * PEER_PRIV_BYTES <= PEER_RING_OFF && PEER_RING_OFF + PEER_NCONS * PEER_R * 1024 <= MISC_OFF && PEER_R <= 64 && (PEER_R & (PEER_R - 1)) == 0 && PEER_NCONS % PEER_NPROD == 0, "PEER LDS map");
DI void glds16(const void* gsrc, unsigned lds_dst) { unsigned keep;
    asm volatile("s_mov_b32 %0, m0\n\ts_mov_b32 m0, %2\n\ts_nop 0\n\tglobal_load_lds_dwordx4 %1, off\n\ts_mov_b32 m0, %0" : "=&s"(keep) : "v"(gsrc), "s"(lds_dst) : "memory"); }
DI void glds16s(const void* sbase, unsigned voff, unsigned lds_dst) { unsigned keep;
    asm volatile("s_mov_b32 %0, m0\n\ts_mov_b32 m0, %3\n\ts_nop 0\n\tglobal_load_lds_dwordx4 %1, %2\n\ts_mov_b32 m0, %0" : "=&s"(keep) : "v"(voff), "s"(sbase), "s"(lds_dst) : "memory"); }
DI void glds16s_x4(const void* sbase, unsigned v0, unsigned v1, unsigned v2, unsigned v3, unsigned lds_dst) { unsigned keep;
    asm volatile("s_mov_b32 %0, m0\n\ts_mov_b32 m0, %6\n\ts_nop 0\n\tglobal_load_lds_dwordx4 %1, %5\n\tglobal_load_lds_dwordx4 %2, %5 offset:1024\n\tglobal_load_lds_dwordx4 %3, %5 offset:2048\n\tglobal_load_lds_dwordx4 %4, %5 offset:3072\n\ts_mov_b32 m0, %0"
                 : "=&s"(keep) : "v"(v0), "v"(v1), "v"(v2), "v"(v3), "s"(sbase), "s"(lds_dst) : "memory"); }
#define PEER_STR2(x) #x
#define PEER_STR(x) PEER_STR2(x)
typedef int i32x4 __attribute__((ext_vector_type(4)));
typedef int i32x8 __attribute__((ext_vector_type(8)));
DI void peer_phase(Frame& F, int tg, bool dry) {
    F.refresh();
    __syncthreads();
    const int lane = F.lane, wv = F.wave;
    volatile LAS unsigned* flags = (volatile LAS unsigned*)(F.lds + PEER_FLAG_OFF);
    if (F.tid <= PEER_NQ) flags[F.tid] = 0u;
    __syncthreads();
    const int NPG = F.G * PEER_NPROD;
    if (wv < PEER_NPROD) {
        const int pg = F.vcu * PEER_NPROD + wv;
        int i = 0;
        for (int tl = pg; tl < TG; tl += NPG, ++i) {
            float tch0 = 0.f;
            if (tl + NPG < TG) tch0 = ((const float*)(F.ws + WS_S) + (size_t)(tl + NPG) * 2048)[lane * 32];
            const int q = PEER_NPROD * i + wv, slot = q % PEER_NQ;
            LAS float* ssc = (LAS float*)(F.lds + slot * PEER_SLOT_BYTES); LAS int* six = (LAS int*)(F.lds + slot * PEER_SLOT_BYTES + 1024);
            while (flags[slot] != 0u) __builtin_amdgcn_s_sleep(2);
            asm volatile("" ::: "memory");
            if (!PSKIP(0)) peer_topk_first((const float*)(F.ws + WS_S) + (size_t)tl * 2048, ssc, six, lane);
            if (PEER_HP > 0 && !PSKIP(1)) peer_topk_second(ssc, six, (LAS int*)(F.lds + slot * PEER_SLOT_BYTES + 2048), (LAS float*)(F.lds + slot * PEER_SLOT_BYTES + 2560), lane, dry ? PROBE_EMASK : 16383, 0, PEER_HP);
            asm volatile("s_waitcnt lgkmcnt(0)" :: "v"(tch0) : "memory");
            if (lane == 0) flags[slot] = (unsigned)q + 1u;
        }
    } else {
        const unsigned char* Ub = F.ws + WS_U; const unsigned char* Vb = F.ws + WS_V; const unsigned lo16 = 16u * (unsigned)(lane & 31);
        const int a16 = (lane ^ 16) << 2, a32 = (lane ^ 32) << 2; const int grp = lane >> 4;
        const int cidx = wv - PEER_NPROD;
        LAS int* sidx = (LAS int*)(F.lds + PEER_PRIV_OFF + cidx * PEER_PRIV_BYTES); LAS float* sgate = (LAS float*)(F.lds + PEER_PRIV_OFF + cidx * PEER_PRIV_BYTES + 512);
        LAS unsigned char* ring = F.lds + PEER_RING_OFF + cidx * (PEER_R * 1024);
        const unsigned ringb = (unsigned)(uintptr_t)ring;
        LAS unsigned char* hrow = F.lds + PEER_PRIV_OFF + cidx * PEER_PRIV_BYTES + 1536;
        unsigned usw[4];
#pragma unroll
        for (int q = 0; q < 4; ++q) usw[q] = 16u * (unsigned)((lane & 31) ^ (2 * q + (lane >> 5))) + (4096u - 1024u * q);
        const LAS unsigned char* uadr[4];
#pragma unroll
        for (int j = 0; j < 4; ++j) uadr[j] = ring + (lane & 15) * 512 + 64 * (j ^ ((lane & 15) >> 2)) + 16 * (grp ^ (lane & 3));
        const int NQTOK = PEER_NPROD * (TG / NPG);
        float gf[16];
#pragma unroll
        for (int cb = 0; cb < 16; ++cb) gf[cb] = F.final_norm_g[lane + 64 * cb];
#define PEER_TICKET(qv) do { int q_ = 0; if (lane == 0) q_ = (int)__hip_atomic_fetch_add((LAS unsigned*)(F.lds + PEER_FLAG_OFF) + PEER_NQ, 1u, __ATOMIC_RELAXED, __HIP_MEMORY_SCOPE_WORKGROUP); qv = __builtin_amdgcn_readfirstlane(q_); } while (0)
#define PEER_TOKEN(qv) ((size_t)tg * TG + (size_t)(F.vcu * PEER_NPROD + ((qv) % PEER_NPROD) + ((qv) / PEER_NPROD) * NPG))
#define PEER_PREFETCH(qv) do { if ((qv) < NQTOK) { const size_t tp_ = PEER_TOKEN(qv); pssp = ((const float*)(F.ws + WS_SSP) + tp_ * 16)[lane & 15]; \
                const bf16* xr_ = (const bf16*)(F.ws + WS_XG) + tp_ * 1024 + 16 * lane; pw0 = *(const u32x4*)xr_; pw1 = *(const u32x4*)(xr_ + 8); } } while (0)
        float pssp = 0.f; u32x4 pw0 = {0u, 0u, 0u, 0u}, pw1 = {0u, 0u, 0u, 0u};
        int q; PEER_TICKET(q); PEER_PREFETCH(q);
        for (;;) {
            if (q >= NQTOK) break;
            const int tl = F.vcu * PEER_NPROD + (q % PEER_NPROD) + (q / PEER_NPROD) * NPG;
            const size_t t = (size_t)tg * TG + tl;
            float tch1 = 0.f, tch2 = 0.f, tch3 = 0.f;
            if (q + PEER_NCONS < NQTOK) { const size_t tn = PEER_TOKEN(q + PEER_NCONS); tch1 = (F.out + tn * 1024)[(lane & 31) * 32];
                tch2 = ((const float*)((const bf16*)(F.ws + WS_XG) + tn * 1024))[(lane & 15) * 32]; tch3 = ((const float*)(F.ws + WS_SSP) + tn * 16)[lane & 15]; }
            const float hs = __builtin_amdgcn_rsqf(row_sum16(pssp) * (1.0f / 1024.0f) + EPS) * PEER_H4_SCALE;
            { const u32x4 w0 = pw0, w1 = pw1;
              u32x2 hq;
              hq.x = __builtin_amdgcn_cvt_scalef32_pk_fp4_f32(0u, bflo(w0[0]) * hs, bfhi(w0[0]) * hs, 1.0f, 0); hq.x = __builtin_amdgcn_cvt_scalef32_pk_fp4_f32(hq.x, bflo(w0[1]) * hs, bfhi(w0[1]) * hs, 1.0f, 1);
              hq.x = __builtin_amdgcn_cvt_scalef32_pk_fp4_f32(hq.x, bflo(w0[2]) * hs, bfhi(w0[2]) * hs, 1.0f, 2); hq.x = __builtin_amdgcn_cvt_scalef32_pk_fp4_f32(hq.x, bflo(w0[3]) * hs, bfhi(w0[3]) * hs, 1.0f, 3);
              hq.y = __builtin_amdgcn_cvt_scalef32_pk_fp4_f32(0u, bflo(w1[0]) * hs, bfhi(w1[0]) * hs, 1.0f, 0); hq.y = __builtin_amdgcn_cvt_scalef32_pk_fp4_f32(hq.y, bflo(w1[1]) * hs, bfhi(w1[1]) * hs, 1.0f, 1);
              hq.y = __builtin_amdgcn_cvt_scalef32_pk_fp4_f32(hq.y, bflo(w1[2]) * hs, bfhi(w1[2]) * hs, 1.0f, 2); hq.y = __builtin_amdgcn_cvt_scalef32_pk_fp4_f32(hq.y, bflo(w1[3]) * hs, bfhi(w1[3]) * hs, 1.0f, 3);
              *(LAS u32x2*)(hrow + 8 * lane) = hq; }
            const float ascale = 1.0f / (PEER_H4_SCALE * PEER_UF4_SCALE);
            const int slot = q % PEER_NQ;
            while (flags[slot] != (unsigned)q + 1u) __builtin_amdgcn_s_sleep(2);
            asm volatile("" ::: "memory");
            if (PEER_HP > 0) { if (lane < 16 * PEER_HP) { sidx[lane] = ((const LAS int*)(F.lds + slot * PEER_SLOT_BYTES + 2048))[lane]; sgate[lane] = ((const LAS float*)(F.lds + slot * PEER_SLOT_BYTES + 2560))[lane]; }
                if (PEER_HP > 4 && lane < 16 * PEER_HP - 64) { sidx[64 + lane] = ((const LAS int*)(F.lds + slot * PEER_SLOT_BYTES + 2048))[64 + lane]; sgate[64 + lane] = ((const LAS float*)(F.lds + slot * PEER_SLOT_BYTES + 2560))[64 + lane]; } }
            if (PEER_HP < 8 && !PSKIP(1)) peer_topk_second((const LAS float*)(F.lds + slot * PEER_SLOT_BYTES), (const LAS int*)(F.lds + slot * PEER_SLOT_BYTES + 1024), sidx, sgate, lane, dry ? PROBE_EMASK : 16383, PEER_HP, 8);
            asm volatile("s_waitcnt lgkmcnt(0)" ::: "memory");
            if (lane == 0) flags[slot] = 0u;
#define PEER_LOADIDX(tile) do { const LAS int* ip_ = sidx + 16 * (tile) + (lane >> 5); _Pragma("unroll") for (int j_ = 0; j_ < 8; ++j_) nx[j_] = (unsigned)ip_[2 * j_]; } while (0)
#define PEER_ISSUE8U(tile) do { if (PROBE_NODMA && dry) break; const unsigned rs_ = (unsigned)__builtin_amdgcn_readfirstlane((int)(ringb + (unsigned)((tile) & 1) * 8192u)); \
                glds16s_x4(Ub - 4096, nx[0] + usw[0], nx[1] + usw[1], nx[2] + usw[2], nx[3] + usw[3], rs_); \
                glds16s_x4(Ub - 4096, nx[4] + (usw[0] ^ 128u), nx[5] + (usw[1] ^ 128u), nx[6] + (usw[2] ^ 128u), nx[7] + (usw[3] ^ 128u), rs_ + 4096u); } while (0)
#define PEER_ISSUE8V(tile) do { if (PROBE_NODMA && dry) break; const unsigned rs_ = (unsigned)__builtin_amdgcn_readfirstlane((int)(ringb + (unsigned)((tile) & 1) * 8192u)); \
                glds16s_x4(Vb - 4096, nx[0] + lo16 + 4096u, nx[1] + lo16 + 3072u, nx[2] + lo16 + 2048u, nx[3] + lo16 + 1024u, rs_); \
                glds16s_x4(Vb - 4096, nx[4] + lo16 + 4096u, nx[5] + lo16 + 3072u, nx[6] + lo16 + 2048u, nx[7] + lo16 + 1024u, rs_ + 4096u); } while (0)
            unsigned nx[8];
            PEER_LOADIDX(0); PEER_ISSUE8U(0); PEER_LOADIDX(1); PEER_ISSUE8U(1); PEER_LOADIDX(2);
            i32x4 hA[8];
#pragma unroll
            for (int ks = 0; ks < 8; ++ks) hA[ks] = *(const LAS i32x4*)(hrow + 64 * ks + 16 * grp);
            float dotA = 0.f, dotB = 0.f;
#pragma unroll 1
            for (int tp = PSKIP(2) ? 4 : 0; tp < 4; ++tp) {
#pragma unroll
                for (int par = 0; par < 2; ++par) { const int tt = 2 * tp + par;
                    asm volatile("s_waitcnt vmcnt(8)" ::: "memory");
                    f32x4 acc = {0.f, 0.f, 0.f, 0.f};
#pragma unroll
                    for (int ks = 0; ks < 8; ++ks) { const i32x4 b_ = *(const LAS i32x4*)(uadr[ks & 3] + 256 * (ks >> 2) + 8192 * par);
                        const i32x8 b8_ = {b_.x, b_.y, b_.z, b_.w, 0, 0, 0, 0};
                        const i32x8 a8_ = {hA[ks].x, hA[ks].y, hA[ks].z, hA[ks].w, 0, 0, 0, 0};
                        acc = __builtin_amdgcn_mfma_scale_f32_16x16x128_f8f6f4(a8_, b8_, acc, 4  , 4  , 0, 127, 0, 127); }
                    dotA = (tt == grp) ? acc[0] : dotA; dotB = (tt == grp + 4) ? acc[0] : dotB;
                    __builtin_amdgcn_sched_barrier(0);
                    if (tp < 3) PEER_ISSUE8U(tt + 2); else PEER_ISSUE8V(tt + 2);
                    PEER_LOADIDX((tt + 3) & 7);
                    __builtin_amdgcn_sched_barrier(0); }
            }
            unsigned loA, hiA, loB, hiB; float bscA, bscB;
            { const float av = dotA * ascale, bv = dotB * ascale;
              const float cA = sgate[lane] * (0.5f * av * (1.0f + erff(av * 0.70710678118654752f))), cB = sgate[64 + lane] * (0.5f * bv * (1.0f + erff(bv * 0.70710678118654752f)));
              const float mxA = __builtin_bit_cast(float, row_max16(__builtin_bit_cast(unsigned, fabsf(cA)))), mxB = __builtin_bit_cast(float, row_max16(__builtin_bit_cast(unsigned, fabsf(cB))));
              const float qsA = mxA > 0.f ? 7.0f * __builtin_amdgcn_rcpf(mxA) : 0.f, qsB = mxB > 0.f ? 7.0f * __builtin_amdgcn_rcpf(mxB) : 0.f;
              const unsigned cqA = ((unsigned)(int)__builtin_rintf(cA * qsA) & 15u) << (4 * (lane & 7)), cqB = ((unsigned)(int)__builtin_rintf(cB * qsB) & 15u) << (4 * (lane & 7));
              loA = (lane & 8) ? 0u : cqA; hiA = (lane & 8) ? cqA : 0u; loB = (lane & 8) ? 0u : cqB; hiB = (lane & 8) ? cqB : 0u;
              loA |= dpp_u<0xB1>(loA); loA |= dpp_u<0x4E>(loA); loA |= dpp_u<0x141>(loA); loA |= dpp_u<0x140>(loA);
              hiA |= dpp_u<0xB1>(hiA); hiA |= dpp_u<0x4E>(hiA); hiA |= dpp_u<0x141>(hiA); hiA |= dpp_u<0x140>(hiA);
              loB |= dpp_u<0xB1>(loB); loB |= dpp_u<0x4E>(loB); loB |= dpp_u<0x141>(loB); loB |= dpp_u<0x140>(loB);
              hiB |= dpp_u<0xB1>(hiB); hiB |= dpp_u<0x4E>(hiB); hiB |= dpp_u<0x141>(hiB); hiB |= dpp_u<0x140>(hiB);
              bscA = mxA * (1.0f / 7.0f); bscB = mxB * (1.0f / 7.0f); }
            float* xo = F.out + t * 1024 + lane;
            float* xst = dry ? (float*)(F.ws + WS_PROJ + (128u << 20)) + (size_t)tl * 1024 + lane : xo;
            float xa[16];
#pragma unroll
            for (int cb = 0; cb < 16; ++cb) xa[cb] = xo[64 * cb];
            const bool early = q + 2 * PEER_NCONS < NQTOK;
            int qn = 0; if (early) { PEER_TICKET(qn); PEER_PREFETCH(qn); }
            float oacc[16];
#pragma unroll
            for (int cb = 0; cb < 16; ++cb) oacc[cb] = 0.f;
            typedef int i32x2 __attribute__((ext_vector_type(2)));
#pragma unroll 1
            for (int vb = PSKIP(3) ? 8 : 0; vb < 8; ++vb) {
                if (vb < 7) asm volatile("s_waitcnt vmcnt(8)" ::: "memory"); else asm volatile("s_waitcnt vmcnt(0)" ::: "memory");
                const int sl_ = 16 * (vb & 3);
                const int clo = __builtin_amdgcn_readlane((int)(vb < 4 ? loA : loB), sl_), chi = __builtin_amdgcn_readlane((int)(vb < 4 ? hiA : hiB), sl_);
                const float bsc = __builtin_bit_cast(float, __builtin_amdgcn_readlane(__builtin_bit_cast(int, vb < 4 ? bscA : bscB), sl_));
                const LAS unsigned char* rowp = ring + (16 * (vb & 1) + (lane & 15)) * 512 + 8 * (lane >> 4);
#pragma unroll
                for (int cb = 0; cb < 16; ++cb) {
                    const i32x2 tr = __builtin_amdgcn_ds_read_tr4_b64_v2i32((LAS i32x2*)(rowp + 32 * cb));
                    const int ai = __builtin_amdgcn_sdot8(chi, tr.y, __builtin_amdgcn_sdot8(clo, tr.x, 0, false), false);
                    oacc[cb] += (float)ai * bsc;
                }
                if (vb < 6) { PEER_ISSUE8V(vb + 2); PEER_LOADIDX((vb + 3) & 7); }
            }
#undef PEER_ISSUE8U
#undef PEER_ISSUE8V
#undef PEER_LOADIDX
            float ss = 0.f;
#pragma unroll
            for (int cb = 0; cb < 16; ++cb) { xa[cb] = xa[cb] + oacc[cb] * (1.0f / PEER_U_SCALE); ss += xa[cb] * xa[cb]; }
            ss = row_sum16(ss); ss += bperm_f(a16, ss); ss += bperm_f(a32, ss);
            const float rf = __builtin_amdgcn_rsqf(ss * (1.0f / 1024.0f) + EPS);
#pragma unroll
            for (int cb = 0; cb < 16; ++cb) xst[64 * cb] = xa[cb] * rf * gf[cb];
            asm volatile("" :: "v"(tch1), "v"(tch2), "v"(tch3));
            if (!early) { PEER_TICKET(qn); PEER_PREFETCH(qn); }
            q = qn;
        }
    }
}

DI void convert_uv(Frame& F, int part, int nparts, int cu, int ncu) {
    F.refresh();
    const int gt = cu * 512 + F.tid, NGT = ncu * 512, per = (2 * 16384 * 64) / nparts;
    for (int id = part * per + gt; id < (part + 1) * per; id += NGT) {
        const int which = id >> 20, off = (id & ((1 << 20) - 1)) * 16;
        const float* src = (which ? F.peer_v : F.peer_u) + off; unsigned char* dst = F.ws + (which ? WS_V : WS_U) + off / 2;
        u32x2 o;
        if (which == 0) {
#pragma unroll
            for (int q = 0; q < 2; ++q) { const f32x4 v0 = *(const f32x4*)(src + 8 * q) * PEER_UF4_SCALE, v1 = *(const f32x4*)(src + 8 * q + 4) * PEER_UF4_SCALE;
                unsigned pk = __builtin_amdgcn_cvt_scalef32_pk_fp4_f32(0u, v0.x, v0.y, 1.0f, 0); pk = __builtin_amdgcn_cvt_scalef32_pk_fp4_f32(pk, v0.z, v0.w, 1.0f, 1);
                pk = __builtin_amdgcn_cvt_scalef32_pk_fp4_f32(pk, v1.x, v1.y, 1.0f, 2); pk = __builtin_amdgcn_cvt_scalef32_pk_fp4_f32(pk, v1.z, v1.w, 1.0f, 3); o[q] = pk; }
        } else {
#pragma unroll
            for (int q = 0; q < 2; ++q) { const f32x4 v0 = *(const f32x4*)(src + 8 * q) * PEER_U_SCALE, v1 = *(const f32x4*)(src + 8 * q + 4) * PEER_U_SCALE; unsigned pk = 0u;
#pragma unroll
                for (int k = 0; k < 4; ++k) { pk |= ((unsigned)(int)__builtin_rintf(fminf(fmaxf(v0[k], -7.f), 7.f)) & 15u) << (4 * k); pk |= ((unsigned)(int)__builtin_rintf(fminf(fmaxf(v1[k], -7.f), 7.f)) & 15u) << (16 + 4 * k); }
                o[q] = pk; }
        }
        *(u32x2*)dst = o;
    }
}

constexpr int N_PHASES = 19;
struct Args { const float* in[17]; float* out; unsigned char* ws; int ph_lo, ph_hi; };

__global__ void __launch_bounds__(NWAVES * 64, 2) fwd_kernel(Args args) {
    extern __shared__ __attribute__((aligned(16))) unsigned char lds_raw[];
    Frame F;
    F.lds = (LAS unsigned char*)lds_raw;
    F.tid = threadIdx.x; F.lane = F.tid & 63; F.wave = __builtin_amdgcn_readfirstlane(F.tid >> 6);
    F.G = gridDim.x; { const int bx = blockIdx.x; F.vcu = (F.G % 8 == 0) ? (bx % 8) * (F.G / 8) + bx / 8 : bx; }
    F.x = args.in[0]; F.mem = args.in[1]; F.norm_mix_g = args.in[2]; F.w_in = args.in[3]; F.hg_lb = args.in[4]; F.hg_norm_g = args.in[5]; F.sc_conv_w = args.in[6];
    F.mem_norm_g = args.in[7]; F.w_mem_kv = args.in[8]; F.w_branch = args.in[9]; F.w_out = args.in[10]; F.norm_ffn_g = args.in[11]; F.peer_w_q = args.in[12];
    F.peer_sub_keys = args.in[13]; F.peer_u = args.in[14]; F.peer_v = args.in[15]; F.final_norm_g = args.in[16];
    F.out = args.out; F.ws = args.ws;
    volatile LAS unsigned* MISC = (volatile LAS unsigned*)(F.lds + MISC_OFF);
    for (int u = F.tid; u < (LDS_BYTES - MISC_OFF) / 4; u += NWAVES * 64) MISC[u] = 0u;
    __syncthreads();
    unsigned* barw = (unsigned*)(F.ws + WS_CTL) + CW_BAR;
    XcdBarrier bar; bar.bar = barw; bar.x = 0; bar.st = nullptr;
    const bool one_launch = (args.ph_hi - args.ph_lo) > 1;
    if (one_launch) bar = xcd_barrier_post(barw, MISC + 8);
    const int lo = args.ph_lo, hi = args.ph_hi;
#define IN(k) (lo <= (k) && (k) < hi)
#ifndef PMASK
#define PMASK 0x3ff
#endif
#define PC_(c) ((PMASK >> (c)) & 1)
#ifndef REP_MASK
#define REP_MASK 0
#endif
#define REPS(c) for (int rep_ = 0; rep_ < 1 + 2 * ((REP_MASK >> (c)) & 1); ++rep_)
#define SEAM(k) do { if (IN(k) && IN((k) + 1)) xcd_barrier(bar); } while (0)
    unsigned char* ws = F.ws;
    const int G = F.G, cid = (int)blockIdx.x;

    if (PC_(0) && IN(0)) { REPS(0) p0_prologue(F); } SEAM(0);

#pragma unroll 1
    for (int g = 0; g < NGRP; ++g) {
        const int pb = 1 + 6 * g;
        if (PC_(1) && IN(pb)) REPS(1) {
            pg8::InOrder S; S.init(TG, PC, G, cid); S.H = (const char*)(ws + WS_XG) + (size_t)g * TG * 1024 * 2; S.Win = (const char*)(ws + WS_WIN); S.Mn = (const char*)(ws + WS_MN); S.Wkv = (const char*)(ws + WS_WKV); S.n_extra = (g == 0) ? 64 : 0;
            pg8::EpiIn E{(bf16*)(ws + WS_PROJ), (bf16*)(ws + WS_KMEM), (bf16*)(ws + WS_VT)};
            pg8::gemm_phase<pg8::EpiIn, pg8::InOrder, true, true>(F.lds, pg8::Gemm{1024, 1024, 1024}, S, E);
            if (cid >= 128) convert_uv(F, g, NGRP, cid - 128, G - 128);
        } SEAM(pb);
        if (PC_(2) && IN(pb + 1)) REPS(2) {
            for (int it = F.vcu * 4; it < BG * 4 * NCHUNK; it += G * 4) { for (int k = 0; k < 4; ++k) hgrn_a_item(F, it + k, k < 3); }
            for (int it = F.vcu; it < BG * 4 * 8; it += G) attn_item(F, g, it);
            conv_phase(F);
        } SEAM(pb + 1);
        if (PC_(3) && IN(pb + 2)) { REPS(3) hgrn_scan(F); } SEAM(pb + 2);
        if (PC_(4) && IN(pb + 3)) REPS(4) { for (int it = F.vcu * 4; it < BG * 4 * NCHUNK; it += G * 4) { for (int k = 0; k < 4; ++k) hgrn_c_item(F, it + k, k < 3); } } SEAM(pb + 3);
        if (PC_(5) && IN(pb + 4)) REPS(5) {
            pg8::BranchOrder S; S.init(TG, 1024, G, cid); S.Y = (const char*)(ws + WS_YHG); S.Wb = (const char*)(ws + WS_WBR);
            pg8::EpiBranch E{(const bf16*)(ws + WS_PROJ), (bf16*)(ws + WS_MACC), (bf16*)(ws + WS_MERGED)};
            pg8::gemm_phase<pg8::EpiBranch, pg8::BranchOrder, true, true>(F.lds, pg8::Gemm{512, 512, 512}, S, E);
        } SEAM(pb + 4);
        if (PC_(6) && IN(pb + 5)) REPS(6) {
            pg8::PlainOrder S; S.init(TG, 1024, G, cid); S.A = (const char*)(ws + WS_MERGED); S.Bt = (const char*)(ws + WS_WOUT); S.a_tile = 256 * 1024 * 2; S.b_tile = 256 * 1024 * 2;
            pg8::EpiOut E{F.x + (size_t)g * TG * 1024, F.out + (size_t)g * TG * 1024, (bf16*)(ws + WS_XG) + (size_t)g * TG * 1024, F.norm_ffn_g, (float*)(ws + WS_SSP) + (size_t)g * TG * 16};
            pg8::gemm_phase<pg8::EpiOut, pg8::PlainOrder, true, true>(F.lds, pg8::Gemm{1024, 1024, 1024}, S, E);
        } SEAM(pb + 5);
    }
#pragma unroll 1
    for (int tg = 0; tg < NGRP; ++tg) {
        const int pb = 13 + 3 * tg;
        if (PC_(7) && IN(pb)) REPS(7) {
            pg8::PlainOrder S; S.init(TG, 2048, G, cid); S.A = (const char*)(ws + WS_XG) + (size_t)tg * TG * 1024 * 2; S.Bt = (const char*)(ws + WS_WQ); S.a_tile = 256 * 1024 * 2; S.b_tile = 256 * 1024 * 2;
            pg8::EpiQ E{(bf16*)(ws + WS_Q), 2048, (const float*)(ws + WS_SSP) + (size_t)tg * TG * 16};
            pg8::gemm_phase<pg8::EpiQ, pg8::PlainOrder, true, true>(F.lds, pg8::Gemm{1024, 1024, 1024}, S, E);
        } SEAM(pb);
        if (PC_(8) && IN(pb + 1)) REPS(8) {
            pg8::ScoreOrder S; S.init(TG, 2048, G, cid); S.Q = (const char*)(ws + WS_Q); S.Kbd = (const char*)(ws + WS_KBD);
            pg8::EpiF32 E{(float*)(ws + WS_S), 2048};
            pg8::gemm_phase<pg8::EpiF32, pg8::ScoreOrder, true, true>(F.lds, pg8::Gemm{2048, 256, 256}, S, E);
        } SEAM(pb + 1);
        if (PC_(9) && IN(pb + 2)) { REPS(9) peer_phase(F, tg, rep_ < 2 * ((REP_MASK >> 9) & 1)); } SEAM(pb + 2);
    }
#undef IN
#undef SEAM
}

extern "C" void kernel_launch(void* const* d_in, const int* in_sizes, int n_in, void* d_out, int out_size, void* d_ws, size_t ws_size, hipStream_t stream) {
    static int ready = 0;
    if (ready == 0) {
        if (n_in != 17 || out_size != T_ALL * D_MODEL || ws_size < WS_END) { fprintf(stderr, "kernel_launch: unexpected shapes (n_in %d, out %d, ws %zu)\n", n_in, out_size, ws_size); ready = -1; return; }
        if (hipFuncSetAttribute((const void*)fwd_kernel, hipFuncAttributeMaxDynamicSharedMemorySize, LDS_BYTES) != hipSuccess) { fprintf(stderr, "kernel_launch: hipFuncSetAttribute failed\n"); ready = -1; return; }
        ready = 1;
    }
    if (ready < 0) return;
    (void)hipMemsetAsync((char*)d_ws + WS_CTL, 0, CTL_ZERO_BYTES, stream);
    Args a{};
    for (int i = 0; i < 17; ++i) a.in[i] = (const float*)d_in[i];
    a.out = (float*)d_out; a.ws = (unsigned char*)d_ws;
    const int grid = 256;
#if MK_N_LAUNCHES == 1
    a.ph_lo = 0; a.ph_hi = N_PHASES;
    hipLaunchKernelGGL(fwd_kernel, dim3(grid), dim3(NWAVES * 64), LDS_BYTES, stream, a);
#else
    for (int li = 0; li < N_PHASES; ++li) { a.ph_lo = li; a.ph_hi = li + 1; hipLaunchKernelGGL(fwd_kernel, dim3(grid), dim3(NWAVES * 64), LDS_BYTES, stream, a); }
#endif
}
```

Measured before the change: 2.168 ms.

## Split PEER phase into separate U and V passes via global record

```diff
diff --git a/kernel.hip b/kernel.hip
--- a/kernel.hip
+++ b/kernel.hip
@@ -45,6 +45,7 @@
 constexpr size_t WS_U = 496 * MiB, WS_V = 504 * MiB;
 constexpr size_t WS_Q = 176 * MiB;
 constexpr size_t WS_S = 256 * MiB;
+constexpr size_t WS_PL = 448 * MiB;
 constexpr size_t WS_END = 512 * MiB;
 constexpr size_t OUT_SST = 64 * MiB;
 
@@ -790,7 +791,7 @@
 __host__ __device__ constexpr int cand_pos(int c) { return cand_i(c) * 16 + (c - cand_off(cand_i(c))); }
 
 #define PEER_CE(i, j) do { const unsigned hi_ = max(k[i], k[j]), lo_ = min(k[i], k[j]); k[i] = hi_; k[j] = lo_; } while (0)
-DI void peer_topk_first(const float* srow, LAS float* ssc, LAS int* six, int lane) {
+DI void peer_topk_first(const float* srow, LAS float* ssc, LAS unsigned char* six, int lane) {
     const int gq = lane >> 4, li = lane & 15;
     const float* sl = srow + (gq >> 1) * 256 + (gq & 1) * 128 + li * 8;
     f32x4 nva = *(const f32x4*)sl, nvb = *(const f32x4*)(sl + 4);
@@ -813,10 +814,10 @@
             k[4] = wn ? k[5] : k[4]; k[5] = wn ? k[6] : k[5]; k[6] = wn ? k[7] : k[6]; k[7] = wn ? 0u : k[7];
         }
         const int o = ((2 * hp + (gq >> 1)) * 2 + (gq & 1)) * 16 + li;
-        ssc[o] = key_val(mine); six[o] = 127 - (int)(mine & 127u);
-    }
-}
-DI void peer_topk_second(const LAS float* ssc, const LAS int* six, LAS int* widx, LAS float* wgate, int lane, int emask, int hd_lo, int hd_hi) {
+        ssc[o] = key_val(mine); six[o] = (unsigned char)(127u - (mine & 127u));
+    }
+}
+DI void peer_topk_second(const LAS float* ssc, const LAS unsigned char* six, LAS int* widx, LAS float* wgate, int lane, int emask, int hd_lo, int hd_hi) {
     const int grp = lane >> 4, li = lane & 15;
     const int ri = li <= 1 ? 0 : li <= 8 ? li - 1 : 8, j0 = li == 1 ? 8 : 0;
     const int L = li <= 2 ? 8 : li == 3 ? 5 : li == 4 ? 4 : li == 5 ? 3 : li <= 8 ? 2 : li == 9 ? 8 : 0;
@@ -844,7 +845,7 @@
         }
         const int tg_ = 255 - (int)(mine & 255u), ci = tg_ >> 4, cj = tg_ & 15;
         const float cs = A[ci] + B[cj];
-        const int ia = six[(hd * 2) * 16 + ci], ib = six[(hd * 2 + 1) * 16 + cj];
+        const int ia = (int)six[(hd * 2) * 16 + ci], ib = (int)six[(hd * 2 + 1) * 16 + cj];
         float mx = cs; mx = fmaxf(mx, dpp_f<0xB1>(mx)); mx = fmaxf(mx, dpp_f<0x4E>(mx)); mx = fmaxf(mx, dpp_f<0x141>(mx)); mx = fmaxf(mx, dpp_f<0x140>(mx));
         const float ev = __builtin_amdgcn_exp2f((cs - mx) * 1.4426950408889634f);
         const float sum = row_sum16(ev);
@@ -857,203 +858,175 @@
 constexpr float PEER_U_SCALE = 32.0f / PEER_QSTEP;
 constexpr float PEER_UF4_SCALE = 64.0f;
 constexpr float PEER_H4_SCALE = 2.0f;
-#ifndef PROBE_SKIP
-#define PROBE_SKIP 0
+#ifndef PEER_VACT
+#define PEER_VACT 8
 #endif
-#define PSKIP(b) ((PROBE_SKIP >> (b)) & 1 && dry)
-#ifndef PROBE_NODMA
-#define PROBE_NODMA 0
+#ifndef PROBE_VMASK
+#define PROBE_VMASK 0xFFFFFFFFu
 #endif
-#ifndef PROBE_EMASK
-#define PROBE_EMASK 16383
-#endif
-#ifndef PEER_VARIANT
-#define PEER_VARIANT 0
-#endif
-#ifndef PEER_R
-#define PEER_R 16
-#endif
-#if PEER_R == 32
-#define PEER_RM4 28
-#elif PEER_R == 16
-#define PEER_RM4 12
-#elif PEER_R == 64
-#define PEER_RM4 60
-#endif
-constexpr int PEER_NPROD = 2, PEER_NCONS = 8 - PEER_NPROD, PEER_CPP = PEER_NCONS / PEER_NPROD;
-constexpr int PEER_NQ = 2 * PEER_NCONS;
-#ifndef PEER_HP
-#define PEER_HP 0
-#endif
-constexpr int PEER_SLOT_BYTES = 3072;
-constexpr int PEER_FLAG_OFF = PEER_NQ * PEER_SLOT_BYTES, PEER_PRIV_OFF = PEER_FLAG_OFF + 64, PEER_PRIV_BYTES = 2560, PEER_RING_OFF = 53248;
-static_assert(PEER_PRIV_OFF + PEER_NCONS * PEER_PRIV_BYTES <= PEER_RING_OFF && PEER_RING_OFF + PEER_NCONS * PEER_R * 1024 <= MISC_OFF && PEER_R <= 64 && (PEER_R & (PEER_R - 1)) == 0 && PEER_NCONS % PEER_NPROD == 0, "PEER LDS map");
-DI void glds16(const void* gsrc, unsigned lds_dst) { unsigned keep;
-    asm volatile("s_mov_b32 %0, m0\n\ts_mov_b32 m0, %2\n\ts_nop 0\n\tglobal_load_lds_dwordx4 %1, off\n\ts_mov_b32 m0, %0" : "=&s"(keep) : "v"(gsrc), "s"(lds_dst) : "memory"); }
-DI void glds16s(const void* sbase, unsigned voff, unsigned lds_dst) { unsigned keep;
-    asm volatile("s_mov_b32 %0, m0\n\ts_mov_b32 m0, %3\n\ts_nop 0\n\tglobal_load_lds_dwordx4 %1, %2\n\ts_mov_b32 m0, %0" : "=&s"(keep) : "v"(voff), "s"(sbase), "s"(lds_dst) : "memory"); }
+constexpr int PEER_REC_WORDS = 160;
+constexpr int PEER_UW_BYTES = 19456, PEER_VW_BYTES = 16896;
+static_assert(8 * PEER_UW_BYTES <= MISC_OFF && 8 * PEER_VW_BYTES <= MISC_OFF && PEER_UW_BYTES % 256 == 0 && PEER_VW_BYTES % 256 == 0, "PEER LDS map");
 DI void glds16s_x4(const void* sbase, unsigned v0, unsigned v1, unsigned v2, unsigned v3, unsigned lds_dst) { unsigned keep;
     asm volatile("s_mov_b32 %0, m0\n\ts_mov_b32 m0, %6\n\ts_nop 0\n\tglobal_load_lds_dwordx4 %1, %5\n\tglobal_load_lds_dwordx4 %2, %5 offset:1024\n\tglobal_load_lds_dwordx4 %3, %5 offset:2048\n\tglobal_load_lds_dwordx4 %4, %5 offset:3072\n\ts_mov_b32 m0, %0"
                  : "=&s"(keep) : "v"(v0), "v"(v1), "v"(v2), "v"(v3), "s"(sbase), "s"(lds_dst) : "memory"); }
-#define PEER_STR2(x) #x
-#define PEER_STR(x) PEER_STR2(x)
+typedef int i32x2 __attribute__((ext_vector_type(2)));
 typedef int i32x4 __attribute__((ext_vector_type(4)));
 typedef int i32x8 __attribute__((ext_vector_type(8)));
-DI void peer_phase(Frame& F, int tg, bool dry) {
+#define PEER_LOADIDX(tile) do { const LAS int* ip_ = sidx + 16 * (tile) + (lane >> 5); _Pragma("unroll") for (int j_ = 0; j_ < 8; ++j_) nx[j_] = (unsigned)ip_[2 * j_]; } while (0)
+
+DI void peer_u_phase(Frame& F, int tg) {
     F.refresh();
     __syncthreads();
+    const int lane = F.lane, wv = F.wave, grp = lane >> 4;
+    LAS unsigned char* wb = F.lds + wv * PEER_UW_BYTES;
+    LAS float* ssc = (LAS float*)wb; LAS unsigned char* six = wb + 1024;
+    LAS int* sidx = (LAS int*)(wb + 1280); LAS float* sgate = (LAS float*)(wb + 1792);
+    LAS unsigned char* hrow = wb + 2304;
+    LAS unsigned char* ring = wb + 3072; const unsigned ringb = (unsigned)(uintptr_t)ring;
+    const unsigned char* Ub = F.ws + WS_U;
+    unsigned usw[4];
+#pragma unroll
+    for (int q = 0; q < 4; ++q) usw[q] = 16u * (unsigned)((lane & 31) ^ (2 * q + (lane >> 5))) + (4096u - 1024u * q);
+    const LAS unsigned char* uadr[4];
+#pragma unroll
+    for (int j = 0; j < 4; ++j) uadr[j] = ring + (lane & 15) * 512 + 64 * (j ^ ((lane & 15) >> 2)) + 16 * (grp ^ (lane & 3));
+#define PEER_ISSUE8U(tile) do { const unsigned rs_ = (unsigned)__builtin_amdgcn_readfirstlane((int)(ringb + (unsigned)((tile) & 1) * 8192u)); \
+        glds16s_x4(Ub - 4096, nx[0] + usw[0], nx[1] + usw[1], nx[2] + usw[2], nx[3] + usw[3], rs_); \
+        glds16s_x4(Ub - 4096, nx[4] + (usw[0] ^ 128u), nx[5] + (usw[1] ^ 128u), nx[6] + (usw[2] ^ 128u), nx[7] + (usw[3] ^ 128u), rs_ + 4096u); } while (0)
+    const int TSTEP = 8 * F.G;
+#pragma unroll 1
+    for (int tl = F.vcu + F.G * wv; tl < TG; tl += TSTEP) {
+        const size_t t = (size_t)tg * TG + tl;
+        const float* srow = (const float*)(F.ws + WS_S) + (size_t)tl * 2048;
+        const float cssp = ((const float*)(F.ws + WS_SSP) + t * 16)[lane & 15];
+        const bf16* xr = (const bf16*)(F.ws + WS_XG) + t * 1024 + 16 * lane; const u32x4 w0 = *(const u32x4*)xr, w1 = *(const u32x4*)(xr + 8);
+        float tch0 = 0.f, tch2 = 0.f, tch3 = 0.f;
+        if (tl + TSTEP < TG) { const size_t tn = t + TSTEP; tch0 = (srow + (size_t)TSTEP * 2048)[lane * 32];
+            tch2 = ((const float*)((const bf16*)(F.ws + WS_XG) + tn * 1024))[(lane & 15) * 32]; tch3 = ((const float*)(F.ws + WS_SSP) + tn * 16)[lane & 15]; }
+        peer_topk_first(srow, ssc, six, lane);
+        peer_topk_second(ssc, six, sidx, sgate, lane, 16383, 0, 8);
+        asm volatile("s_waitcnt lgkmcnt(0)" ::: "memory");
+        unsigned nx[8];
+        PEER_LOADIDX(0); PEER_ISSUE8U(0); PEER_LOADIDX(1); PEER_ISSUE8U(1); PEER_LOADIDX(2);
+        const float hs = __builtin_amdgcn_rsqf(row_sum16(cssp) * (1.0f / 1024.0f) + EPS) * PEER_H4_SCALE;
+        { u32x2 hq;
+          hq.x = __builtin_amdgcn_cvt_scalef32_pk_fp4_f32(0u, bflo(w0[0]) * hs, bfhi(w0[0]) * hs, 1.0f, 0); hq.x = __builtin_amdgcn_cvt_scalef32_pk_fp4_f32(hq.x, bflo(w0[1]) * hs, bfhi(w0[1]) * hs, 1.0f, 1);
+          hq.x = __builtin_amdgcn_cvt_scalef32_pk_fp4_f32(hq.x, bflo(w0[2]) * hs, bfhi(w0[2]) * hs, 1.0f, 2); hq.x = __builtin_amdgcn_cvt_scalef32_pk_fp4_f32(hq.x, bflo(w0[3]) * hs, bfhi(w0[3]) * hs, 1.0f, 3);
+          hq.y = __builtin_amdgcn_cvt_scalef32_pk_fp4_f32(0u, bflo(w1[0]) * hs, bfhi(w1[0]) * hs, 1.0f, 0); hq.y = __builtin_amdgcn_cvt_scalef32_pk_fp4_f32(hq.y, bflo(w1[1]) * hs, bfhi(w1[1]) * hs, 1.0f, 1);
+          hq.y = __builtin_amdgcn_cvt_scalef32_pk_fp4_f32(hq.y, bflo(w1[2]) * hs, bfhi(w1[2]) * hs, 1.0f, 2); hq.y = __builtin_amdgcn_cvt_scalef32_pk_fp4_f32(hq.y, bflo(w1[3]) * hs, bfhi(w1[3]) * hs, 1.0f, 3);
+          *(LAS u32x2*)(hrow + 8 * lane) = hq; }
+        i32x4 hA[8];
+#pragma unroll
+        for (int ks = 0; ks < 8; ++ks) hA[ks] = *(const LAS i32x4*)(hrow + 64 * ks + 16 * grp);
+        float dotA = 0.f, dotB = 0.f;
+#pragma unroll 1
+        for (int tt = 0; tt < 8; ++tt) {
+            const int rp = (tt & 1) * 8192;
+            if (tt < 7) asm volatile("s_waitcnt vmcnt(8)" ::: "memory"); else asm volatile("s_waitcnt vmcnt(0)" ::: "memory");
+            f32x4 acc = {0.f, 0.f, 0.f, 0.f};
+#pragma unroll
+            for (int ks = 0; ks < 8; ++ks) { const i32x4 b_ = *(const LAS i32x4*)(uadr[ks & 3] + rp + 256 * (ks >> 2));
+                const i32x8 b8_ = {b_.x, b_.y, b_.z, b_.w, 0, 0, 0, 0};
+                const i32x8 a8_ = {hA[ks].x, hA[ks].y, hA[ks].z, hA[ks].w, 0, 0, 0, 0};
+                acc = __builtin_amdgcn_mfma_scale_f32_16x16x128_f8f6f4(a8_, b8_, acc, 4  , 4  , 0, 127, 0, 127); }
+            dotA = (tt == grp) ? acc[0] : dotA; dotB = (tt == grp + 4) ? acc[0] : dotB;
+            __builtin_amdgcn_sched_barrier(0);
+            if (tt < 6) { PEER_ISSUE8U(tt + 2); PEER_LOADIDX((tt + 3) & 7); }
+            __builtin_amdgcn_sched_barrier(0);
+        }
+        const float ascale = 1.0f / (PEER_H4_SCALE * PEER_UF4_SCALE);
+        unsigned loA, hiA, loB, hiB; float bscA, bscB;
+        { const float av = dotA * ascale, bv = dotB * ascale;
+          const float cA = sgate[lane] * (0.5f * av * (1.0f + erff(av * 0.70710678118654752f))), cB = sgate[64 + lane] * (0.5f * bv * (1.0f + erff(bv * 0.70710678118654752f)));
+          const float mxA = __builtin_bit_cast(float, row_max16(__builtin_bit_cast(unsigned, fabsf(cA)))), mxB = __builtin_bit_cast(float, row_max16(__builtin_bit_cast(unsigned, fabsf(cB))));
+          const float qsA = mxA > 0.f ? 7.0f * __builtin_amdgcn_rcpf(mxA) : 0.f, qsB = mxB > 0.f ? 7.0f * __builtin_amdgcn_rcpf(mxB) : 0.f;
+          const unsigned cqA = ((unsigned)(int)__builtin_rintf(cA * qsA) & 15u) << (4 * (lane & 7)), cqB = ((unsigned)(int)__builtin_rintf(cB * qsB) & 15u) << (4 * (lane & 7));
+          loA = (lane & 8) ? 0u : cqA; hiA = (lane & 8) ? cqA : 0u; loB = (lane & 8) ? 0u : cqB; hiB = (lane & 8) ? cqB : 0u;
+          loA |= dpp_u<0xB1>(loA); loA |= dpp_u<0x4E>(loA); loA |= dpp_u<0x141>(loA); loA |= dpp_u<0x140>(loA);
+          hiA |= dpp_u<0xB1>(hiA); hiA |= dpp_u<0x4E>(hiA); hiA |= dpp_u<0x141>(hiA); hiA |= dpp_u<0x140>(hiA);
+          loB |= dpp_u<0xB1>(loB); loB |= dpp_u<0x4E>(loB); loB |= dpp_u<0x141>(loB); loB |= dpp_u<0x140>(loB);
+          hiB |= dpp_u<0xB1>(hiB); hiB |= dpp_u<0x4E>(hiB); hiB |= dpp_u<0x141>(hiB); hiB |= dpp_u<0x140>(hiB);
+          bscA = mxA * (1.0f / 7.0f); bscB = mxB * (1.0f / 7.0f); }
+        unsigned* rec = (unsigned*)(F.ws + WS_PL) + t * PEER_REC_WORDS;
+        rec[lane] = (unsigned)sidx[lane]; rec[64 + lane] = (unsigned)sidx[64 + lane];
+        if ((lane & 15) == 0) { rec[128 + grp] = loA; rec[132 + grp] = loB; rec[136 + grp] = hiA; rec[140 + grp] = hiB; rec[144 + grp] = __builtin_bit_cast(unsigned, bscA); rec[148 + grp] = __builtin_bit_cast(unsigned, bscB); }
+        asm volatile("" :: "v"(tch0), "v"(tch2), "v"(tch3));
+    }
+#undef PEER_ISSUE8U
+}
+
+DI void peer_v_phase(Frame& F, int tg, bool dry) {
+    F.refresh();
+    __syncthreads();
     const int lane = F.lane, wv = F.wave;
-    volatile LAS unsigned* flags = (volatile LAS unsigned*)(F.lds + PEER_FLAG_OFF);
-    if (F.tid <= PEER_NQ) flags[F.tid] = 0u;
-    __syncthreads();
-    const int NPG = F.G * PEER_NPROD;
-    if (wv < PEER_NPROD) {
-        const int pg = F.vcu * PEER_NPROD + wv;
-        int i = 0;
-        for (int tl = pg; tl < TG; tl += NPG, ++i) {
-            float tch0 = 0.f;
-            if (tl + NPG < TG) tch0 = ((const float*)(F.ws + WS_S) + (size_t)(tl + NPG) * 2048)[lane * 32];
-            const int q = PEER_NPROD * i + wv, slot = q % PEER_NQ;
-            LAS float* ssc = (LAS float*)(F.lds + slot * PEER_SLOT_BYTES); LAS int* six = (LAS int*)(F.lds + slot * PEER_SLOT_BYTES + 1024);
-            while (flags[slot] != 0u) __builtin_amdgcn_s_sleep(2);
-            asm volatile("" ::: "memory");
-            if (!PSKIP(0)) peer_topk_first((const float*)(F.ws + WS_S) + (size_t)tl * 2048, ssc, six, lane);
-            if (PEER_HP > 0 && !PSKIP(1)) peer_topk_second(ssc, six, (LAS int*)(F.lds + slot * PEER_SLOT_BYTES + 2048), (LAS float*)(F.lds + slot * PEER_SLOT_BYTES + 2560), lane, dry ? PROBE_EMASK : 16383, 0, PEER_HP);
-            asm volatile("s_waitcnt lgkmcnt(0)" :: "v"(tch0) : "memory");
-            if (lane == 0) flags[slot] = (unsigned)q + 1u;
+    LAS unsigned char* wb = F.lds + wv * PEER_VW_BYTES;
+    LAS int* sidx = (LAS int*)wb;
+    LAS unsigned char* ring = wb + 512; const unsigned ringb = (unsigned)(uintptr_t)ring;
+    const unsigned char* Vb = F.ws + WS_V;
+    const int a16 = (lane ^ 16) << 2, a32 = (lane ^ 32) << 2;
+    unsigned usw[4];
+#pragma unroll
+    for (int q = 0; q < 4; ++q) usw[q] = 16u * (unsigned)((lane & 31) ^ (2 * q + (lane >> 5))) + (4096u - 1024u * q);
+#define PEER_ISSUE8V(tile) do { const unsigned rs_ = (unsigned)__builtin_amdgcn_readfirstlane((int)(ringb + (unsigned)((tile) & 1) * 8192u)); \
+        glds16s_x4(Vb - 4096, nx[0] + usw[0], nx[1] + usw[1], nx[2] + usw[2], nx[3] + usw[3], rs_); \
+        glds16s_x4(Vb - 4096, nx[4] + (usw[0] ^ 128u), nx[5] + (usw[1] ^ 128u), nx[6] + (usw[2] ^ 128u), nx[7] + (usw[3] ^ 128u), rs_ + 4096u); } while (0)
+    unsigned vxo[8];
+#pragma unroll
+    for (int l = 0; l < 8; ++l) vxo[l] = 32u * (unsigned)(l ^ ((lane & 15) >> 1));
+    const LAS unsigned char* rowb0 = ring + (lane & 15) * 512 + 16 * (((lane >> 5) ^ lane) & 1) + 8 * ((lane >> 4) & 1);
+    float gf[16];
+#pragma unroll
+    for (int cb = 0; cb < 16; ++cb) gf[cb] = F.final_norm_g[lane + 64 * cb];
+    const int TSTEP = PEER_VACT * F.G;
+    if (wv >= PEER_VACT) return;
+    unsigned pi0 = 0u, pi1 = 0u, pcw = 0u; float px[16];
+#define PEER_VFETCH(tl_) do { const size_t t_ = (size_t)tg * TG + (tl_); const unsigned* rec_ = (const unsigned*)(F.ws + WS_PL) + t_ * PEER_REC_WORDS; pi0 = rec_[lane]; pi1 = rec_[64 + lane]; pcw = rec_[128 + (lane & 31)]; \
+        const float* xo_ = F.out + t_ * 1024 + lane; _Pragma("unroll") for (int cb = 0; cb < 16; ++cb) px[cb] = xo_[64 * cb]; } while (0)
+    { const int tl0 = F.vcu + F.G * wv; if (tl0 < TG) PEER_VFETCH(tl0); else {
+#pragma unroll
+        for (int cb = 0; cb < 16; ++cb) px[cb] = 0.f; } }
+#pragma unroll 1
+    for (int tl = F.vcu + F.G * wv; tl < TG; tl += TSTEP) {
+        const size_t t = (size_t)tg * TG + tl;
+        const unsigned cw = pcw; float xa[16];
+#pragma unroll
+        for (int cb = 0; cb < 16; ++cb) xa[cb] = px[cb];
+        sidx[lane] = (int)(dry ? pi0 & PROBE_VMASK : pi0); sidx[64 + lane] = (int)(dry ? pi1 & PROBE_VMASK : pi1);
+        if (tl + TSTEP < TG) PEER_VFETCH(tl + TSTEP);
+        asm volatile("s_waitcnt lgkmcnt(0)" ::: "memory");
+        unsigned nx[8];
+        PEER_LOADIDX(0); PEER_ISSUE8V(0); PEER_LOADIDX(1); PEER_ISSUE8V(1); PEER_LOADIDX(2);
+        float oacc[16];
+#pragma unroll
+        for (int cb = 0; cb < 16; ++cb) oacc[cb] = 0.f;
+#pragma unroll 1
+        for (int vb = 0; vb < 8; ++vb) {
+            if (vb < 7) asm volatile("s_waitcnt vmcnt(8)" ::: "memory"); else asm volatile("s_waitcnt vmcnt(0)" ::: "memory");
+            const int clo = __builtin_amdgcn_readlane((int)cw, vb), chi = __builtin_amdgcn_readlane((int)cw, 8 + vb);
+            const float bsc = __builtin_bit_cast(float, __builtin_amdgcn_readlane((int)cw, 16 + vb));
+            const LAS unsigned char* rowp = rowb0 + (vb & 1) * 8192;
+#pragma unroll
+            for (int cb = 0; cb < 16; ++cb) {
+                const i32x2 tr = __builtin_amdgcn_ds_read_tr4_b64_v2i32((LAS i32x2*)(rowp + vxo[cb & 7] + 256 * (cb >> 3)));
+                const int ai = __builtin_amdgcn_sdot8(chi, tr.y, __builtin_amdgcn_sdot8(clo, tr.x, 0, false), false);
+                oacc[cb] += (float)ai * bsc;
+            }
+            if (vb < 6) { PEER_ISSUE8V(vb + 2); PEER_LOADIDX((vb + 3) & 7); }
         }
-    } else {
-        const unsigned char* Ub = F.ws + WS_U; const unsigned char* Vb = F.ws + WS_V; const unsigned lo16 = 16u * (unsigned)(lane & 31);
-        const int a16 = (lane ^ 16) << 2, a32 = (lane ^ 32) << 2; const int grp = lane >> 4;
-        const int cidx = wv - PEER_NPROD;
-        LAS int* sidx = (LAS int*)(F.lds + PEER_PRIV_OFF + cidx * PEER_PRIV_BYTES); LAS float* sgate = (LAS float*)(F.lds + PEER_PRIV_OFF + cidx * PEER_PRIV_BYTES + 512);
-        LAS unsigned char* ring = F.lds + PEER_RING_OFF + cidx * (PEER_R * 1024);
-        const unsigned ringb = (unsigned)(uintptr_t)ring;
-        LAS unsigned char* hrow = F.lds + PEER_PRIV_OFF + cidx * PEER_PRIV_BYTES + 1536;
-        unsigned usw[4];
-#pragma unroll
-        for (int q = 0; q < 4; ++q) usw[q] = 16u * (unsigned)((lane & 31) ^ (2 * q + (lane >> 5))) + (4096u - 1024u * q);
-        const LAS unsigned char* uadr[4];
-#pragma unroll
-        for (int j = 0; j < 4; ++j) uadr[j] = ring + (lane & 15) * 512 + 64 * (j ^ ((lane & 15) >> 2)) + 16 * (grp ^ (lane & 3));
-        const int NQTOK = PEER_NPROD * (TG / NPG);
-        float gf[16];
-#pragma unroll
-        for (int cb = 0; cb < 16; ++cb) gf[cb] = F.final_norm_g[lane + 64 * cb];
-#define PEER_TICKET(qv) do { int q_ = 0; if (lane == 0) q_ = (int)__hip_atomic_fetch_add((LAS unsigned*)(F.lds + PEER_FLAG_OFF) + PEER_NQ, 1u, __ATOMIC_RELAXED, __HIP_MEMORY_SCOPE_WORKGROUP); qv = __builtin_amdgcn_readfirstlane(q_); } while (0)
-#define PEER_TOKEN(qv) ((size_t)tg * TG + (size_t)(F.vcu * PEER_NPROD + ((qv) % PEER_NPROD) + ((qv) / PEER_NPROD) * NPG))
-#define PEER_PREFETCH(qv) do { if ((qv) < NQTOK) { const size_t tp_ = PEER_TOKEN(qv); pssp = ((const float*)(F.ws + WS_SSP) + tp_ * 16)[lane & 15]; \
-                const bf16* xr_ = (const bf16*)(F.ws + WS_XG) + tp_ * 1024 + 16 * lane; pw0 = *(const u32x4*)xr_; pw1 = *(const u32x4*)(xr_ + 8); } } while (0)
-        float pssp = 0.f; u32x4 pw0 = {0u, 0u, 0u, 0u}, pw1 = {0u, 0u, 0u, 0u};
-        int q; PEER_TICKET(q); PEER_PREFETCH(q);
-        for (;;) {
-            if (q >= NQTOK) break;
-            const int tl = F.vcu * PEER_NPROD + (q % PEER_NPROD) + (q / PEER_NPROD) * NPG;
-            const size_t t = (size_t)tg * TG + tl;
-            float tch1 = 0.f, tch2 = 0.f, tch3 = 0.f;
-            if (q + PEER_NCONS < NQTOK) { const size_t tn = PEER_TOKEN(q + PEER_NCONS); tch1 = (F.out + tn * 1024)[(lane & 31) * 32];
-                tch2 = ((const float*)((const bf16*)(F.ws + WS_XG) + tn * 1024))[(lane & 15) * 32]; tch3 = ((const float*)(F.ws + WS_SSP) + tn * 16)[lane & 15]; }
-            const float hs = __builtin_amdgcn_rsqf(row_sum16(pssp) * (1.0f / 1024.0f) + EPS) * PEER_H4_SCALE;
-            { const u32x4 w0 = pw0, w1 = pw1;
-              u32x2 hq;
-              hq.x = __builtin_amdgcn_cvt_scalef32_pk_fp4_f32(0u, bflo(w0[0]) * hs, bfhi(w0[0]) * hs, 1.0f, 0); hq.x = __builtin_amdgcn_cvt_scalef32_pk_fp4_f32(hq.x, bflo(w0[1]) * hs, bfhi(w0[1]) * hs, 1.0f, 1);
-              hq.x = __builtin_amdgcn_cvt_scalef32_pk_fp4_f32(hq.x, bflo(w0[2]) * hs, bfhi(w0[2]) * hs, 1.0f, 2); hq.x = __builtin_amdgcn_cvt_scalef32_pk_fp4_f32(hq.x, bflo(w0[3]) * hs, bfhi(w0[3]) * hs, 1.0f, 3);
-              hq.y = __builtin_amdgcn_cvt_scalef32_pk_fp4_f32(0u, bflo(w1[0]) * hs, bfhi(w1[0]) * hs, 1.0f, 0); hq.y = __builtin_amdgcn_cvt_scalef32_pk_fp4_f32(hq.y, bflo(w1[1]) * hs, bfhi(w1[1]) * hs, 1.0f, 1);
-              hq.y = __builtin_amdgcn_cvt_scalef32_pk_fp4_f32(hq.y, bflo(w1[2]) * hs, bfhi(w1[2]) * hs, 1.0f, 2); hq.y = __builtin_amdgcn_cvt_scalef32_pk_fp4_f32(hq.y, bflo(w1[3]) * hs, bfhi(w1[3]) * hs, 1.0f, 3);
-              *(LAS u32x2*)(hrow + 8 * lane) = hq; }
-            const float ascale = 1.0f / (PEER_H4_SCALE * PEER_UF4_SCALE);
-            const int slot = q % PEER_NQ;
-            while (flags[slot] != (unsigned)q + 1u) __builtin_amdgcn_s_sleep(2);
-            asm volatile("" ::: "memory");
-            if (PEER_HP > 0) { if (lane < 16 * PEER_HP) { sidx[lane] = ((const LAS int*)(F.lds + slot * PEER_SLOT_BYTES + 2048))[lane]; sgate[lane] = ((const LAS float*)(F.lds + slot * PEER_SLOT_BYTES + 2560))[lane]; }
-                if (PEER_HP > 4 && lane < 16 * PEER_HP - 64) { sidx[64 + lane] = ((const LAS int*)(F.lds + slot * PEER_SLOT_BYTES + 2048))[64 + lane]; sgate[64 + lane] = ((const LAS float*)(F.lds + slot * PEER_SLOT_BYTES + 2560))[64 + lane]; } }
-            if (PEER_HP < 8 && !PSKIP(1)) peer_topk_second((const LAS float*)(F.lds + slot * PEER_SLOT_BYTES), (const LAS int*)(F.lds + slot * PEER_SLOT_BYTES + 1024), sidx, sgate, lane, dry ? PROBE_EMASK : 16383, PEER_HP, 8);
-            asm volatile("s_waitcnt lgkmcnt(0)" ::: "memory");
-            if (lane == 0) flags[slot] = 0u;
-#define PEER_LOADIDX(tile) do { const LAS int* ip_ = sidx + 16 * (tile) + (lane >> 5); _Pragma("unroll") for (int j_ = 0; j_ < 8; ++j_) nx[j_] = (unsigned)ip_[2 * j_]; } while (0)
-#define PEER_ISSUE8U(tile) do { if (PROBE_NODMA && dry) break; const unsigned rs_ = (unsigned)__builtin_amdgcn_readfirstlane((int)(ringb + (unsigned)((tile) & 1) * 8192u)); \
-                glds16s_x4(Ub - 4096, nx[0] + usw[0], nx[1] + usw[1], nx[2] + usw[2], nx[3] + usw[3], rs_); \
-                glds16s_x4(Ub - 4096, nx[4] + (usw[0] ^ 128u), nx[5] + (usw[1] ^ 128u), nx[6] + (usw[2] ^ 128u), nx[7] + (usw[3] ^ 128u), rs_ + 4096u); } while (0)
-#define PEER_ISSUE8V(tile) do { if (PROBE_NODMA && dry) break; const unsigned rs_ = (unsigned)__builtin_amdgcn_readfirstlane((int)(ringb + (unsigned)((tile) & 1) * 8192u)); \
-                glds16s_x4(Vb - 4096, nx[0] + lo16 + 4096u, nx[1] + lo16 + 3072u, nx[2] + lo16 + 2048u, nx[3] + lo16 + 1024u, rs_); \
-                glds16s_x4(Vb - 4096, nx[4] + lo16 + 4096u, nx[5] + lo16 + 3072u, nx[6] + lo16 + 2048u, nx[7] + lo16 + 1024u, rs_ + 4096u); } while (0)
-            unsigned nx[8];
-            PEER_LOADIDX(0); PEER_ISSUE8U(0); PEER_LOADIDX(1); PEER_ISSUE8U(1); PEER_LOADIDX(2);
-            i32x4 hA[8];
-#pragma unroll
-            for (int ks = 0; ks < 8; ++ks) hA[ks] = *(const LAS i32x4*)(hrow + 64 * ks + 16 * grp);
-            float dotA = 0.f, dotB = 0.f;
-#pragma unroll 1
-            for (int tp = PSKIP(2) ? 4 : 0; tp < 4; ++tp) {
-#pragma unroll
-                for (int par = 0; par < 2; ++par) { const int tt = 2 * tp + par;
-                    asm volatile("s_waitcnt vmcnt(8)" ::: "memory");
-                    f32x4 acc = {0.f, 0.f, 0.f, 0.f};
-#pragma unroll
-                    for (int ks = 0; ks < 8; ++ks) { const i32x4 b_ = *(const LAS i32x4*)(uadr[ks & 3] + 256 * (ks >> 2) + 8192 * par);
-                        const i32x8 b8_ = {b_.x, b_.y, b_.z, b_.w, 0, 0, 0, 0};
-                        const i32x8 a8_ = {hA[ks].x, hA[ks].y, hA[ks].z, hA[ks].w, 0, 0, 0, 0};
-                        acc = __builtin_amdgcn_mfma_scale_f32_16x16x128_f8f6f4(a8_, b8_, acc, 4  , 4  , 0, 127, 0, 127); }
-                    dotA = (tt == grp) ? acc[0] : dotA; dotB = (tt == grp + 4) ? acc[0] : dotB;
-                    __builtin_amdgcn_sched_barrier(0);
-                    if (tp < 3) PEER_ISSUE8U(tt + 2); else PEER_ISSUE8V(tt + 2);
-                    PEER_LOADIDX((tt + 3) & 7);
-                    __builtin_amdgcn_sched_barrier(0); }
-            }
-            unsigned loA, hiA, loB, hiB; float bscA, bscB;
-            { const float av = dotA * ascale, bv = dotB * ascale;
-              const float cA = sgate[lane] * (0.5f * av * (1.0f + erff(av * 0.70710678118654752f))), cB = sgate[64 + lane] * (0.5f * bv * (1.0f + erff(bv * 0.70710678118654752f)));
-              const float mxA = __builtin_bit_cast(float, row_max16(__builtin_bit_cast(unsigned, fabsf(cA)))), mxB = __builtin_bit_cast(float, row_max16(__builtin_bit_cast(unsigned, fabsf(cB))));
-              const float qsA = mxA > 0.f ? 7.0f * __builtin_amdgcn_rcpf(mxA) : 0.f, qsB = mxB > 0.f ? 7.0f * __builtin_amdgcn_rcpf(mxB) : 0.f;
-              const unsigned cqA = ((unsigned)(int)__builtin_rintf(cA * qsA) & 15u) << (4 * (lane & 7)), cqB = ((unsigned)(int)__builtin_rintf(cB * qsB) & 15u) << (4 * (lane & 7));
-              loA = (lane & 8) ? 0u : cqA; hiA = (lane & 8) ? cqA : 0u; loB = (lane & 8) ? 0u : cqB; hiB = (lane & 8) ? cqB : 0u;
-              loA |= dpp_u<0xB1>(loA); loA |= dpp_u<0x4E>(loA); loA |= dpp_u<0x141>(loA); loA |= dpp_u<0x140>(loA);
-              hiA |= dpp_u<0xB1>(hiA); hiA |= dpp_u<0x4E>(hiA); hiA |= dpp_u<0x141>(hiA); hiA |= dpp_u<0x140>(hiA);
-              loB |= dpp_u<0xB1>(loB); loB |= dpp_u<0x4E>(loB); loB |= dpp_u<0x141>(loB); loB |= dpp_u<0x140>(loB);
-              hiB |= dpp_u<0xB1>(hiB); hiB |= dpp_u<0x4E>(hiB); hiB |= dpp_u<0x141>(hiB); hiB |= dpp_u<0x140>(hiB);
-              bscA = mxA * (1.0f / 7.0f); bscB = mxB * (1.0f / 7.0f); }
-            float* xo = F.out + t * 1024 + lane;
-            float* xst = dry ? (float*)(F.ws + WS_PROJ + (128u << 20)) + (size_t)tl * 1024 + lane : xo;
-            float xa[16];
-#pragma unroll
-            for (int cb = 0; cb < 16; ++cb) xa[cb] = xo[64 * cb];
-            const bool early = q + 2 * PEER_NCONS < NQTOK;
-            int qn = 0; if (early) { PEER_TICKET(qn); PEER_PREFETCH(qn); }
-            float oacc[16];
-#pragma unroll
-            for (int cb = 0; cb < 16; ++cb) oacc[cb] = 0.f;
-            typedef int i32x2 __attribute__((ext_vector_type(2)));
-#pragma unroll 1
-            for (int vb = PSKIP(3) ? 8 : 0; vb < 8; ++vb) {
-                if (vb < 7) asm volatile("s_waitcnt vmcnt(8)" ::: "memory"); else asm volatile("s_waitcnt vmcnt(0)" ::: "memory");
-                const int sl_ = 16 * (vb & 3);
-                const int clo = __builtin_amdgcn_readlane((int)(vb < 4 ? loA : loB), sl_), chi = __builtin_amdgcn_readlane((int)(vb < 4 ? hiA : hiB), sl_);
-                const float bsc = __builtin_bit_cast(float, __builtin_amdgcn_readlane(__builtin_bit_cast(int, vb < 4 ? bscA : bscB), sl_));
-                const LAS unsigned char* rowp = ring + (16 * (vb & 1) + (lane & 15)) * 512 + 8 * (lane >> 4);
-#pragma unroll
-                for (int cb = 0; cb < 16; ++cb) {
-                    const i32x2 tr = __builtin_amdgcn_ds_read_tr4_b64_v2i32((LAS i32x2*)(rowp + 32 * cb));
-                    const int ai = __builtin_amdgcn_sdot8(chi, tr.y, __builtin_amdgcn_sdot8(clo, tr.x, 0, false), false);
-                    oacc[cb] += (float)ai * bsc;
-                }
-                if (vb < 6) { PEER_ISSUE8V(vb + 2); PEER_LOADIDX((vb + 3) & 7); }
-            }
-#undef PEER_ISSUE8U
+        float* xo = dry ? (float*)(F.ws + WS_PROJ + (128u << 20)) + (size_t)tl * 1024 + lane : F.out + t * 1024 + lane;
+        float ss = 0.f;
+#pragma unroll
+        for (int cb = 0; cb < 16; ++cb) { xa[cb] = xa[cb] + oacc[cb] * (1.0f / PEER_U_SCALE); ss += xa[cb] * xa[cb]; }
+        ss = row_sum16(ss); ss += bperm_f(a16, ss); ss += bperm_f(a32, ss);
+        const float rf = __builtin_amdgcn_rsqf(ss * (1.0f / 1024.0f) + EPS);
+#pragma unroll
+        for (int cb = 0; cb < 16; ++cb) xo[64 * cb] = xa[cb] * rf * gf[cb];
+    }
+#undef PEER_VFETCH
 #undef PEER_ISSUE8V
+}
 #undef PEER_LOADIDX
-            float ss = 0.f;
-#pragma unroll
-            for (int cb = 0; cb < 16; ++cb) { xa[cb] = xa[cb] + oacc[cb] * (1.0f / PEER_U_SCALE); ss += xa[cb] * xa[cb]; }
-            ss = row_sum16(ss); ss += bperm_f(a16, ss); ss += bperm_f(a32, ss);
-            const float rf = __builtin_amdgcn_rsqf(ss * (1.0f / 1024.0f) + EPS);
-#pragma unroll
-            for (int cb = 0; cb < 16; ++cb) xst[64 * cb] = xa[cb] * rf * gf[cb];
-            asm volatile("" :: "v"(tch1), "v"(tch2), "v"(tch3));
-            if (!early) { PEER_TICKET(qn); PEER_PREFETCH(qn); }
-            q = qn;
-        }
-    }
-}
 
 DI void convert_uv(Frame& F, int part, int nparts, int cu, int ncu) {
     F.refresh();
@@ -1078,7 +1051,7 @@
     }
 }
 
-constexpr int N_PHASES = 19;
+constexpr int N_PHASES = 21;
 struct Args { const float* in[17]; float* out; unsigned char* ws; int ph_lo, ph_hi; };
 
 __global__ void __launch_bounds__(NWAVES * 64, 2) fwd_kernel(Args args) {
@@ -1143,7 +1116,7 @@
     }
 #pragma unroll 1
     for (int tg = 0; tg < NGRP; ++tg) {
-        const int pb = 13 + 3 * tg;
+        const int pb = 13 + 4 * tg;
         if (PC_(7) && IN(pb)) REPS(7) {
             pg8::PlainOrder S; S.init(TG, 2048, G, cid); S.A = (const char*)(ws + WS_XG) + (size_t)tg * TG * 1024 * 2; S.Bt = (const char*)(ws + WS_WQ); S.a_tile = 256 * 1024 * 2; S.b_tile = 256 * 1024 * 2;
             pg8::EpiQ E{(bf16*)(ws + WS_Q), 2048, (const float*)(ws + WS_SSP) + (size_t)tg * TG * 16};
@@ -1154,7 +1127,8 @@
             pg8::EpiF32 E{(float*)(ws + WS_S), 2048};
             pg8::gemm_phase<pg8::EpiF32, pg8::ScoreOrder, true, true>(F.lds, pg8::Gemm{2048, 256, 256}, S, E);
         } SEAM(pb + 1);
-        if (PC_(9) && IN(pb + 2)) { REPS(9) peer_phase(F, tg, rep_ < 2 * ((REP_MASK >> 9) & 1)); } SEAM(pb + 2);
+        if (PC_(9) && IN(pb + 2)) { REPS(9) peer_u_phase(F, tg); } SEAM(pb + 2);
+        if (PC_(9) && IN(pb + 3)) { REPS(10) peer_v_phase(F, tg, rep_ < 2 * ((REP_MASK >> 10) & 1)); } SEAM(pb + 3);
     }
 #undef IN
 #undef SEAM
```

After: 2.069 ms. 1.05x faster.
